# Optimization experiments

Measured on AMD Instinct MI355X. Metric: run time of the kernel, lower is better.

Reference implementation:

```python
"""Hybrid diffusion / flow-matching trunk: one inference step serving two request groups with shared weights.

Layers (DEPTH = 4):
  even layers: one combined input projection -> bidirectional chunked GLA heads (4)
               || bidirectional chunkwise retention heads (4) -> concat -> one output projection
  odd layers : multi-head latent attention (8 heads, low-rank compressed KV, decoupled rotary key)
  every layer: squared-ReLU MLP; sandwich RMSNorm around each sub-layer; adaLN shift/scale/gate
               from SiLU(c) for latent tokens or SiLU(c_ctx) for context tokens.
Context tokens read only context tokens; latent tokens read all context + all latent tokens
(softmax: one softmax over [context keys, latent keys]; scans: latent scan starts from the
final context state of the same direction). Latent positions: 2-D axial rotary on the grid
(row = t // GRID_W, col = t % GRID_W); context carries no position.

Inputs: x_prompt (BATCH, SEQ, D_MODEL); x_sample (DEC_BATCH, DEC_SEQ, D_MODEL);
  cache_ckv (DEC_BATCH, N_ODD, PAST_LEN, KV_LORA); cache_kpe (DEC_BATCH, N_ODD, PAST_LEN, QK_ROPE);
  state_gla (DEC_BATCH, N_EVEN, 2, H_A, DK_A, DV_A); state_ret (DEC_BATCH, N_EVEN, 2, H_B, DK_B, DV_B);
  c (DEC_BATCH, D_MODEL); c_ctx (D_MODEL,); then the weights.
Returns (y_prompt, y_sample, new_ckv, new_kpe, new_state_gla, new_state_ret):
  y_prompt (BATCH, SEQ, D_MODEL), y_sample (DEC_BATCH, DEC_SEQ, D_MODEL),
  new_ckv (BATCH, N_ODD, SEQ, KV_LORA), new_kpe (BATCH, N_ODD, SEQ, QK_ROPE),
  new_state_gla (BATCH, N_EVEN, 2, H_A, DK_A, DV_A), new_state_ret (BATCH, N_EVEN, 2, H_B, DK_B, DV_B)
  (axis 2 of scan states: 0 = forward direction, 1 = backward direction).
"""
import jax, jax.numpy as jnp
from jax import lax
import numpy as np

D_MODEL = 1024
BATCH = 16
SEQ = 256
DEPTH = 4
DEC_BATCH = 8
DEC_SEQ = 2048
PAST_LEN = 256

GRID_W = 64
N_EVEN = (DEPTH + 1) // 2
N_ODD = DEPTH // 2
D_FF = 4 * D_MODEL
EPS = 1e-6
ROPE_BASE = 10000.0
CHUNK = 64
Q_BLOCK = 128
H_A = 4
DK_A = 64
DV_A = 128
GATE_RANK = 16
GATE_NORM = 16.0
H_B = 4
DK_B = 64
DV_B = 128
H_C = 8
Q_LORA = 256
KV_LORA = 256
QK_NOPE = 128
QK_ROPE = 64
V_HEAD_C = 128
A_QK = H_A * DK_A
A_V = H_A * DV_A
B_QK = H_B * DK_B
B_V = H_B * DV_B
EVEN_SPLITS = (A_QK, A_QK, A_V, A_V, 2 * GATE_RANK, B_QK, B_QK, B_V, B_V)
EVEN_IN = 2 * A_QK + 2 * A_V + 2 * GATE_RANK + 2 * B_QK + 2 * B_V
EVEN_OUT = A_V + B_V
ODD_SPLITS = (Q_LORA, KV_LORA, QK_ROPE)
ODD_IN = Q_LORA + KV_LORA + QK_ROPE


def rms_norm(x, g=None):
    xf = x.astype(jnp.float32)
    y = xf * lax.rsqrt(jnp.mean(jnp.square(xf), axis=-1, keepdims=True) + EPS)
    if g is not None:
        y = y * g.astype(jnp.float32)
    return y.astype(x.dtype)


def split_cols(x, sizes):
    return jnp.split(x, np.cumsum(sizes)[:-1].tolist(), axis=-1)


def ada_mod(cond, w_ada, b_ada):
    m = jnp.einsum('bd,de->be', jax.nn.silu(cond), w_ada) + b_ada
    return jnp.split(m[:, None, :], 6, axis=-1)


def pre_norm_mod(x, g, shift, scale):
    return rms_norm(x, g) * (1.0 + scale) + shift


def post_norm_residual(x, y, g, gate):
    return x + gate * rms_norm(y, g)


def sq_relu_mlp(h, w1, w2):
    u = jax.nn.relu(jnp.einsum('bld,df->blf', h, w1))
    return jnp.einsum('blf,fd->bld', jnp.square(u), w2)


def axial_rope(rows, rot_dim):
    row = jnp.repeat(jnp.arange(rows), GRID_W).astype(jnp.float32)
    col = jnp.tile(jnp.arange(GRID_W), rows).astype(jnp.float32)
    n_freq = rot_dim // 4
    inv = ROPE_BASE ** (-jnp.arange(n_freq, dtype=jnp.float32) / n_freq)
    ang = jnp.concatenate([row[:, None] * inv, col[:, None] * inv], axis=-1)
    return jnp.cos(ang), jnp.sin(ang)


def apply_rope(x, cos, sin):
    half = x.shape[-1] // 2
    xf = x.astype(jnp.float32)
    x1, x2 = xf[..., :half], xf[..., half:]
    c, s = cos[None, :, None, :], sin[None, :, None, :]
    return jnp.concatenate([x1 * c - x2 * s, x1 * s + x2 * c], axis=-1).astype(x.dtype)


def chunked_gated_scan(q, k, v, log_a, s0):
    '''S_t = diag(exp(log_a_t)) S_{t-1} + k_t^T v_t ; o_t = q_t S_t, in chunkwise form.
    q, k, log_a (B, L, H, dk); v (B, L, H, dv); s0 (B, H, dk, dv). Returns o (B, L, H, dv), S_final.'''
    nb, L, H, _ = q.shape
    dv = v.shape[-1]
    n = L // CHUNK

    def to_chunks(t):
        t = t.astype(jnp.float32).reshape(nb, n, CHUNK, H, t.shape[-1])
        return jnp.transpose(t, (1, 0, 3, 2, 4))

    qc, kc, vc, gc = to_chunks(q), to_chunks(k), to_chunks(v), to_chunks(log_a)
    causal_in_chunk = jnp.tril(jnp.ones((CHUNK, CHUNK), dtype=bool))

    def step(S, inp):
        qi, ki, vi, gi = inp
        b = jnp.cumsum(gi, axis=2)
        b_last = b[:, :, -1:, :]
        q_dec = qi * jnp.exp(b)
        k_inv = ki * jnp.exp(-b)
        a = jnp.where(causal_in_chunk, jnp.einsum('bhik,bhjk->bhij', q_dec, k_inv), 0.0)
        o = jnp.einsum('bhik,bhkv->bhiv', q_dec, S) + jnp.einsum('bhij,bhjv->bhiv', a, vi)
        k_up = ki * jnp.exp(b_last - b)
        S_new = jnp.exp(b_last[:, :, 0, :])[..., None] * S + jnp.einsum('bhjk,bhjv->bhkv', k_up, vi)
        return S_new, o

    S_fin, oc = lax.scan(step, s0.astype(jnp.float32), (qc, kc, vc, gc))
    o = jnp.transpose(oc, (1, 0, 3, 2, 4)).reshape(nb, L, H, dv)
    return o.astype(q.dtype), S_fin


def bidir_scan(q, k, v, log_a_fwd, log_a_bwd, s_fwd, s_bwd):
    flip = lambda t: jnp.flip(t, axis=1)
    o_f, S_f = chunked_gated_scan(q, k, v, log_a_fwd, s_fwd)
    o_b, S_b = chunked_gated_scan(flip(q), flip(k), flip(v), flip(log_a_bwd), s_bwd)
    return o_f + flip(o_b), S_f, S_b


def even_mixer(h, w_in, w_gk2, b_gk2, gla_norm, ret_decay, w_out, s_gla, s_ret, rope):
    '''GLA heads || retention heads. h (B, L, D); s_gla (B, 2, H_A, DK_A, DV_A); s_ret (B, 2, H_B, DK_B, DV_B).'''
    nb, L, _ = h.shape
    proj = jnp.einsum('bld,de->ble', h, w_in)
    qa, ka, va, ga, gk_lr, qb, kb, vb, gb = split_cols(proj, EVEN_SPLITS)
    qa = qa.reshape(nb, L, H_A, DK_A) * DK_A ** -0.5
    ka = ka.reshape(nb, L, H_A, DK_A)
    va = va.reshape(nb, L, H_A, DV_A)
    gate_pre = jnp.einsum('bldr,drk->bldk', gk_lr.reshape(nb, L, 2, GATE_RANK), w_gk2) + b_gk2
    log_a = (jax.nn.log_sigmoid(gate_pre.astype(jnp.float32)) / GATE_NORM).reshape(nb, L, 2, H_A, DK_A)
    o_a, sa_f, sa_b = bidir_scan(qa, ka, va, log_a[:, :, 0], log_a[:, :, 1], s_gla[:, 0], s_gla[:, 1])
    o_a = rms_norm(o_a, gla_norm).reshape(nb, L, A_V) * jax.nn.silu(ga)
    qb = qb.reshape(nb, L, H_B, DK_B)
    kb = kb.reshape(nb, L, H_B, DK_B) * DK_B ** -0.5
    vb = vb.reshape(nb, L, H_B, DV_B)
    if rope is not None:
        qb, kb = apply_rope(qb, *rope), apply_rope(kb, *rope)
    log_g = -jnp.exp(ret_decay.astype(jnp.float32))
    g_f = jnp.broadcast_to(log_g[0][:, None], (nb, L, H_B, DK_B))
    g_b = jnp.broadcast_to(log_g[1][:, None], (nb, L, H_B, DK_B))
    o_b, sb_f, sb_b = bidir_scan(qb, kb, vb, g_f, g_b, s_ret[:, 0], s_ret[:, 1])
    o_b = rms_norm(o_b).reshape(nb, L, B_V) * jax.nn.silu(gb)
    y = jnp.einsum('ble,ed->bld', jnp.concatenate([o_a, o_b], axis=-1), w_out)
    return y, jnp.stack([sa_f, sa_b], axis=1), jnp.stack([sb_f, sb_b], axis=1)


def blocked_attention(q, k, v):
    nb, Lq, H, dq = q.shape
    dv = v.shape[-1]
    scale = dq ** -0.5
    kf, vf = k.astype(jnp.float32), v.astype(jnp.float32)
    qblocks = jnp.moveaxis(q.reshape(nb, Lq // Q_BLOCK, Q_BLOCK, H, dq), 1, 0)

    def one_block(qi):
        s = jnp.einsum('bqhd,bkhd->bhqk', qi.astype(jnp.float32), kf) * scale
        p = jax.nn.softmax(s, axis=-1)
        return jnp.einsum('bhqk,bkhv->bqhv', p, vf).astype(q.dtype)

    out = lax.map(one_block, qblocks)
    return jnp.moveaxis(out, 0, 1).reshape(nb, Lq, H, dv)


def mla_expand(ckv, kpe, w_kv_b, rope):
    nb, L, _ = ckv.shape
    kv = jnp.einsum('blr,re->ble', ckv, w_kv_b).reshape(nb, L, H_C, QK_NOPE + V_HEAD_C)
    k_pe = kpe[:, :, None, :]
    if rope is not None:
        k_pe = apply_rope(k_pe, *rope)
    k = jnp.concatenate([kv[..., :QK_NOPE], jnp.broadcast_to(k_pe, (nb, L, H_C, QK_ROPE))], axis=-1)
    return k, kv[..., QK_NOPE:]


def mla_mixer(h, w_in, q_a_norm, w_q_b, kv_a_norm, w_kv_b, w_out, rope, ckv_ctx=None, kpe_ctx=None):
    nb, L, _ = h.shape
    q_lat, ckv, kpe = split_cols(jnp.einsum('bld,de->ble', h, w_in), ODD_SPLITS)
    q = jnp.einsum('blr,re->ble', rms_norm(q_lat, q_a_norm), w_q_b).reshape(nb, L, H_C, QK_NOPE + QK_ROPE)
    ckv = rms_norm(ckv, kv_a_norm)
    k, v = mla_expand(ckv, kpe, w_kv_b, rope)
    if rope is not None:
        q = jnp.concatenate([q[..., :QK_NOPE], apply_rope(q[..., QK_NOPE:], *rope)], axis=-1)
    if ckv_ctx is not None:
        k_c, v_c = mla_expand(ckv_ctx, kpe_ctx, w_kv_b, None)
        k = jnp.concatenate([k_c, k], axis=1)
        v = jnp.concatenate([v_c, v], axis=1)
    o = blocked_attention(q, k, v)
    y = jnp.einsum('ble,ed->bld', o.reshape(nb, L, H_C * V_HEAD_C), w_out)
    return y, ckv, kpe


def setup_inputs(seed: int = 0) -> dict:
    key = jax.random.key(seed)
    ks = iter(jax.random.split(key, 32))
    nrm = lambda shape, scale: jax.random.normal(next(ks), shape, jnp.float32) * scale
    gain = lambda shape: 1.0 + nrm(shape, 0.05)
    decay_init = jnp.log(-jnp.log1p(-(2.0 ** (-5.0 - jnp.arange(H_B, dtype=jnp.float32)))))
    return {
        'x_prompt': nrm((BATCH, SEQ, D_MODEL), 1.0),
        'x_sample': nrm((DEC_BATCH, DEC_SEQ, D_MODEL), 1.0),
        'cache_ckv': nrm((DEC_BATCH, N_ODD, PAST_LEN, KV_LORA), 1.0),
        'cache_kpe': nrm((DEC_BATCH, N_ODD, PAST_LEN, QK_ROPE), 1.0),
        'state_gla': nrm((DEC_BATCH, N_EVEN, 2, H_A, DK_A, DV_A), 1.0),
        'state_ret': nrm((DEC_BATCH, N_EVEN, 2, H_B, DK_B, DV_B), 1.0),
        'c': nrm((DEC_BATCH, D_MODEL), 1.0),
        'c_ctx': nrm((D_MODEL,), 1.0),
        'w_ada': nrm((DEPTH, D_MODEL, 6 * D_MODEL), 0.5 * D_MODEL ** -0.5),
        'b_ada': nrm((DEPTH, 6 * D_MODEL), 0.02),
        'norm_mix_pre': gain((DEPTH, D_MODEL)),
        'norm_mix_post': gain((DEPTH, D_MODEL)),
        'norm_mlp_pre': gain((DEPTH, D_MODEL)),
        'norm_mlp_post': gain((DEPTH, D_MODEL)),
        'w_in_even': nrm((N_EVEN, D_MODEL, EVEN_IN), D_MODEL ** -0.5),
        'w_gk2': nrm((N_EVEN, 2, GATE_RANK, A_QK), GATE_RANK ** -0.5),
        'b_gk2': nrm((N_EVEN, 2, A_QK), 0.1),
        'gla_norm': gain((N_EVEN, DV_A)),
        'ret_decay': decay_init + nrm((N_EVEN, 2, H_B), 0.05),
        'w_out_even': nrm((N_EVEN, EVEN_OUT, D_MODEL), EVEN_OUT ** -0.5),
        'w_in_odd': nrm((N_ODD, D_MODEL, ODD_IN), D_MODEL ** -0.5),
        'q_a_norm': gain((N_ODD, Q_LORA)),
        'w_q_b': nrm((N_ODD, Q_LORA, H_C * (QK_NOPE + QK_ROPE)), Q_LORA ** -0.5),
        'kv_a_norm': gain((N_ODD, KV_LORA)),
        'w_kv_b': nrm((N_ODD, KV_LORA, H_C * (QK_NOPE + V_HEAD_C)), KV_LORA ** -0.5),
        'w_out_odd': nrm((N_ODD, H_C * V_HEAD_C, D_MODEL), (H_C * V_HEAD_C) ** -0.5),
        'w_mlp1': nrm((DEPTH, D_MODEL, D_FF), D_MODEL ** -0.5),
        'w_mlp2': nrm((DEPTH, D_FF, D_MODEL), D_FF ** -0.5),
    }


def reference(x_prompt, x_sample, cache_ckv, cache_kpe, state_gla, state_ret, c, c_ctx,
              w_ada, b_ada, norm_mix_pre, norm_mix_post, norm_mlp_pre, norm_mlp_post,
              w_in_even, w_gk2, b_gk2, gla_norm, ret_decay, w_out_even,
              w_in_odd, q_a_norm, w_q_b, kv_a_norm, w_kv_b, w_out_odd,
              w_mlp1, w_mlp2):
    n_lat = x_sample.shape[1]
    rows = n_lat // GRID_W
    rope_ret = axial_rope(rows, DK_B)
    rope_mla = axial_rope(rows, QK_ROPE)
    nb_ctx = x_prompt.shape[0]
    zero_gla = jnp.zeros((nb_ctx, 2, H_A, DK_A, DV_A), jnp.float32)
    zero_ret = jnp.zeros((nb_ctx, 2, H_B, DK_B, DV_B), jnp.float32)

    xc, xl = x_prompt, x_sample
    new_ckv, new_kpe, new_gla, new_ret = [], [], [], []
    for l in range(DEPTH):
        i = l // 2
        sh1c, sc1c, gt1c, sh2c, sc2c, gt2c = ada_mod(c_ctx[None, :], w_ada[l], b_ada[l])
        sh1l, sc1l, gt1l, sh2l, sc2l, gt2l = ada_mod(c, w_ada[l], b_ada[l])
        hc = pre_norm_mod(xc, norm_mix_pre[l], sh1c, sc1c)
        hl = pre_norm_mod(xl, norm_mix_pre[l], sh1l, sc1l)
        if l % 2 == 0:
            ew = (w_in_even[i], w_gk2[i], b_gk2[i], gla_norm[i], ret_decay[i], w_out_even[i])
            yc, sg, sr = even_mixer(hc, *ew, zero_gla, zero_ret, None)
            yl, _, _ = even_mixer(hl, *ew, state_gla[:, i], state_ret[:, i], rope_ret)
            new_gla.append(sg)
            new_ret.append(sr)
        else:
            ow = (w_in_odd[i], q_a_norm[i], w_q_b[i], kv_a_norm[i], w_kv_b[i], w_out_odd[i])
            yc, ckv_c, kpe_c = mla_mixer(hc, *ow, None)
            yl, _, _ = mla_mixer(hl, *ow, rope_mla, cache_ckv[:, i], cache_kpe[:, i])
            new_ckv.append(ckv_c)
            new_kpe.append(kpe_c)
        xc = post_norm_residual(xc, yc, norm_mix_post[l], gt1c)
        xl = post_norm_residual(xl, yl, norm_mix_post[l], gt1l)
        hc = pre_norm_mod(xc, norm_mlp_pre[l], sh2c, sc2c)
        hl = pre_norm_mod(xl, norm_mlp_pre[l], sh2l, sc2l)
        xc = post_norm_residual(xc, sq_relu_mlp(hc, w_mlp1[l], w_mlp2[l]), norm_mlp_post[l], gt2c)
        xl = post_norm_residual(xl, sq_relu_mlp(hl, w_mlp1[l], w_mlp2[l]), norm_mlp_post[l], gt2l)

    return (xc, xl, jnp.stack(new_ckv, axis=1), jnp.stack(new_kpe, axis=1),
            jnp.stack(new_gla, axis=1), jnp.stack(new_ret, axis=1))
```

## Files before the change

kernel.hip:

```cpp
#include <hip/hip_runtime.h>
#include <hip/hip_bf16.h>
#include <cstdio>
#include <cstdint>
namespace pg8 {
#define PG8_LAS __attribute__((address_space(3)))
typedef unsigned short bf16_t;
typedef short bf16x8 __attribute__((ext_vector_type(8)));
typedef float f32x4 __attribute__((ext_vector_type(4)));
typedef unsigned u32x4 __attribute__((ext_vector_type(4)));
constexpr int BM = 256, BK = 64, HALF = 128, HTB = HALF * BK * 2  , STAGE_BYTES = 8 * HTB, NXCD = 8, WGM = 8;

__host__ __device__ __forceinline__ int lds_byte(int r, int c) { const int st = (r >> 4) * 2 + (c >> 5), rr = r & 15, cc = c & 31, ob = rr * 64 + cc * 2; return st * 1024 + (ob ^ (((ob >> 9) & 1) << 5)); }
__host__ __device__ __forceinline__ void stage_rc(int b, int& R, int& C) { const int st = b / 1024, sb = b % 1024, swz = sb ^ (((sb >> 9) & 1) << 5); R = (st >> 1) * 16 + swz / 64; C = (st & 1) * 32 + (swz % 64) / 2; }
__host__ __device__ __forceinline__ int perm32(int rho) { const int n = rho >> 4, i = rho & 15; return 8 * (i >> 2) + 4 * n + (i & 3); }

struct Unit { int pm, pn, ks, kt0, nt; };
struct Gemm { const bf16_t* A; const bf16_t* Bt; int M, N, K; };

struct StaticOrder {
    int nM, nN, nwg, G, c, ntk;
    __host__ __device__ void init(int M, int N, int G_, int c_, int K) { nM = M / BM; nN = N / BM; nwg = nM * nN; G = G_; c = c_; ntk = K / BK; }
    __host__ __device__ bool next(int i, Unit& u) const {
        const long L = (long)i * G + c; if (L >= nwg) return false;
        int wgid = (int)L; { const int q = nwg / NXCD, r = nwg % NXCD, xcd = wgid % NXCD, off = wgid / NXCD; wgid = (xcd < r ? xcd * (q + 1) : r * (q + 1) + (xcd - r) * q) + off; }
        const int nig = WGM * nN, gid = wgid / nig, fm = gid * WGM, gsz = (nM - fm) < WGM ? (nM - fm) : WGM;
        u.pm = fm + ((wgid % nig) % gsz); u.pn = (wgid % nig) / gsz; u.ks = -1; u.kt0 = 0; u.nt = ntk; return true;
    }
    __device__ __forceinline__ void a_ready(const Unit&) const {}
    __device__ __forceinline__ void done(const Unit&) const {}
};


struct TailSplitOrder {
    int c, ntk, mode;
    __device__ void init(int c_, int K, int mode_) { c = c_; ntk = K / BK; mode = mode_; }
    __device__ bool next(int i, Unit& u) const {
        const int xcd = c & 7, j = c >> 3;
        const int round = mode == 2 ? i + 1 : i;
        if (round == 0) { u.pm = xcd * 8 + (j & 7); u.pn = j >> 3; u.ks = -1; u.kt0 = 0; u.nt = ntk; return true; }
        if (round == 1 && mode != 1) { u.pm = 64 + xcd * 2 + (j & 1); u.pn = (j >> 1) & 3; u.ks = j >> 3; u.nt = ntk >> 2; u.kt0 = u.ks * u.nt; return true; }
        return false;
    }
    __device__ __forceinline__ void a_ready(const Unit&) const {}
    __device__ __forceinline__ void done(const Unit&) const {}
};

typedef float f32x2c_t __attribute__((ext_vector_type(2))); typedef __bf16 bf16x2c_t __attribute__((ext_vector_type(2)));
__device__ __forceinline__ unsigned cvt_pk_bf16(float lo, float hi) { f32x2c_t v = {lo, hi}; bf16x2c_t b = __builtin_convertvector(v, bf16x2c_t); return __builtin_bit_cast(unsigned, b); }

template <int ACT> struct EpiBf16 {
    static constexpr bool PERM = true, AFTER_DRAIN = false;
    bf16_t* O; int ldc;
    __device__ __forceinline__ void operator()(const f32x4 (&acc)[2][2][4][2], const Unit& u, int wr, int wc, int fr, int fq) const {
        const int row0 = u.pm * BM + wr * 64 + fr; const int col0 = u.pn * BM + wc * 32 + 8 * fq;
#pragma unroll
        for (int ai = 0; ai < 2; ++ai)
#pragma unroll
            for (int m = 0; m < 4; ++m) { bf16_t* rowp = O + (size_t)(row0 + ai * HALF + m * 16) * ldc + col0;
#pragma unroll
                for (int bj = 0; bj < 2; ++bj) { f32x4 v0 = acc[ai][bj][m][0], v1 = acc[ai][bj][m][1];
                    if (ACT == 1) {
#pragma unroll
                        for (int j = 0; j < 4; ++j) { const float a = fmaxf(v0[j], 0.f), b = fmaxf(v1[j], 0.f); v0[j] = a * a; v1[j] = b * b; } }
                    u32x4 w; w.x = cvt_pk_bf16(v0[0], v0[1]); w.y = cvt_pk_bf16(v0[2], v0[3]); w.z = cvt_pk_bf16(v1[0], v1[1]); w.w = cvt_pk_bf16(v1[2], v1[3]);
                    *(u32x4*)(rowp + bj * HALF) = w; } }
    }
};
struct EpiYsplit {
    static constexpr bool PERM = true, AFTER_DRAIN = false;
    bf16_t* Y; float* SL;
    __device__ __forceinline__ void operator()(const f32x4 (&acc)[2][2][4][2], const Unit& u, int wr, int wc, int fr, int fq) const {
        const int row0 = u.pm * BM + wr * 64 + fr; const int col0 = u.pn * BM + wc * 32 + 8 * fq;
        if (u.ks < 0) {
#pragma unroll
            for (int ai = 0; ai < 2; ++ai)
#pragma unroll
                for (int m = 0; m < 4; ++m) { bf16_t* rowp = Y + (size_t)(row0 + ai * HALF + m * 16) * 1024 + col0;
#pragma unroll
                    for (int bj = 0; bj < 2; ++bj) { const f32x4 v0 = acc[ai][bj][m][0], v1 = acc[ai][bj][m][1];
                        u32x4 w; w.x = cvt_pk_bf16(v0[0], v0[1]); w.y = cvt_pk_bf16(v0[2], v0[3]); w.z = cvt_pk_bf16(v1[0], v1[1]); w.w = cvt_pk_bf16(v1[2], v1[3]);
                        *(u32x4*)(rowp + bj * HALF) = w; } }
        } else {
            float* base = SL + (size_t)u.ks * (4096 * 1024);
#pragma unroll
            for (int ai = 0; ai < 2; ++ai)
#pragma unroll
                for (int m = 0; m < 4; ++m) { float* rowp = base + (size_t)(row0 - 16384 + ai * HALF + m * 16) * 1024 + col0;
#pragma unroll
                    for (int bj = 0; bj < 2; ++bj) { *(f32x4*)(rowp + bj * HALF) = acc[ai][bj][m][0]; *(f32x4*)(rowp + bj * HALF + 4) = acc[ai][bj][m][1]; } }
        }
    }
};
struct EpiOddIn {
    static constexpr bool PERM = false, AFTER_DRAIN = true;
    bf16_t* QN; bf16_t* ACKV; float* KPERAW; float* out_ckv; float* out_kpe; const float* gq; const float* gkv; int li;
    __device__ __forceinline__ void fused(f32x4 (&acc)[2][2][4][2], const Unit& u, int wr, int wc, int fr, int fq, PG8_LAS unsigned char* lds, int wid, int lane) const {
        PG8_LAS float* P = (PG8_LAS float*)lds;
        if (u.pn < 2) {
#pragma unroll
            for (int ai = 0; ai < 2; ++ai)
#pragma unroll
                for (int m = 0; m < 4; ++m) { float s = 0.f;
#pragma unroll
                    for (int bj = 0; bj < 2; ++bj)
#pragma unroll
                        for (int n = 0; n < 2; ++n) { const f32x4 x = acc[ai][bj][m][n]; s += (x[0] * x[0] + x[1] * x[1]) + (x[2] * x[2] + x[3] * x[3]); }
                    s += __shfl_xor(s, 16); s += __shfl_xor(s, 32);
                    if (fq == 0) P[(ai * HALF + wr * 64 + m * 16 + fr) * 4 + wc] = s; }
        }
        asm volatile("s_waitcnt lgkmcnt(0)" ::: "memory"); __builtin_amdgcn_s_barrier(); asm volatile("" ::: "memory");
        if (u.pn < 2) {
            const float* gv = u.pn == 0 ? gq : gkv;
#pragma unroll
            for (int ai = 0; ai < 2; ++ai)
#pragma unroll
                for (int m = 0; m < 4; ++m) { const int r = ai * HALF + wr * 64 + m * 16 + fr; const int grow = u.pm * BM + r;
                    const float tot = (P[r * 4 + 0] + P[r * 4 + 1]) + (P[r * 4 + 2] + P[r * 4 + 3]);
                    const float rstd = 1.0f / sqrtf(tot * (1.0f / 256.0f) + 1e-6f);
                    const int drow = grow < 4096 ? grow : 4096 + ((grow - 4096) >> 11) * 2304 + 256 + ((grow - 4096) & 2047);
#pragma unroll
                    for (int bj = 0; bj < 2; ++bj)
#pragma unroll
                        for (int n = 0; n < 2; ++n) { const int col = bj * HALF + wc * 32 + n * 16 + 4 * fq; const f32x4 g = *(const f32x4*)(gv + col);
                            const f32x4 v = acc[ai][bj][m][n] * rstd * g;
                            unsigned long long w = (unsigned long long)cvt_pk_bf16(v[0], v[1]) | ((unsigned long long)cvt_pk_bf16(v[2], v[3]) << 32);
                            if (u.pn == 0) *(unsigned long long*)(QN + (size_t)grow * 256 + col) = w;
                            else { *(unsigned long long*)(ACKV + (size_t)drow * 256 + col) = w;
                                   if (grow < 4096) *(f32x4*)(out_ckv + ((size_t)((grow >> 8) * 2 + li) * 256 + (grow & 255)) * 256 + col) = v; } } }
        } else if (wc < 2) {
#pragma unroll
            for (int ai = 0; ai < 2; ++ai)
#pragma unroll
                for (int m = 0; m < 4; ++m) { const int r = ai * HALF + wr * 64 + m * 16 + fr; const int grow = u.pm * BM + r;
#pragma unroll
                    for (int n = 0; n < 2; ++n) { const int col = wc * 32 + n * 16 + 4 * fq; const f32x4 v = acc[ai][0][m][n];
                        *(f32x4*)(KPERAW + (size_t)grow * 64 + col) = v;
                        if (grow < 4096) *(f32x4*)(out_kpe + ((size_t)((grow >> 8) * 2 + li) * 256 + (grow & 255)) * 64 + col) = v; } }
        }
    }
};

template <class Epi, class Sched, bool ALIGN_EPI = false, bool SP2 = false>
__device__ __forceinline__ void gemm_phase(PG8_LAS unsigned char* lds, const Gemm g, const Sched& S, const Epi& E, const int tid) {
    const int  wid = __builtin_amdgcn_readfirstlane(tid >> 6), lane = tid & 63, wr = wid >> 2, wc = wid & 3, fr = lane & 15, fq = lane >> 4;
    const int K = g.K;
    unsigned voffA[2], voffB[2];
#pragma unroll
    for (int i = 0; i < 2; ++i) { int R, C; stage_rc(tid * 16 + i * 8192, R, C); const int Rb = Epi::PERM ? ((R & ~31) + perm32(R & 31)) : R;
        voffA[i] = (unsigned)(R * K + C) * 2u; voffB[i] = (unsigned)(Rb * K + C) * 2u; }
    const size_t kstep = (size_t)(BK * 2);
    const size_t hstep = (size_t)HALF * K * 2;
    const size_t tstep = 2 * hstep;
    const unsigned ldsw = (unsigned)wid * 1024u;
    const int aoff = lds_byte(wr * 64 + fr, fq * 8), boff = lds_byte(wc * 32 + fr, fq * 8);
#define PG8_SA(b, h) (((b) * 2 + (h)) * HTB)
#define PG8_SB(b, h) ((4 + (b) * 2 + (h)) * HTB)
#define PG8_STAGE(bufoff, gbase, voff) do { _Pragma("unroll") for (int _i = 0; _i < 2; ++_i) \
        __builtin_amdgcn_global_load_lds((const unsigned*)((const char*)(gbase) + (voff)[_i]), (PG8_LAS unsigned*)(lds + (bufoff) + ldsw + _i * 8192), 16, 0, 0); } while (0)
#define PG8_LDA(dst, b, h) do { _Pragma("unroll") for (int m = 0; m < 4; ++m) _Pragma("unroll") for (int k = 0; k < 2; ++k) dst[m][k] = *(const PG8_LAS bf16x8*)(lds + PG8_SA(b, h) + aoff + m * 2048 + k * 1024); } while (0)
#define PG8_LDB(dst, b, h) do { _Pragma("unroll") for (int n = 0; n < 2; ++n) _Pragma("unroll") for (int k = 0; k < 2; ++k) dst[n][k] = *(const PG8_LAS bf16x8*)(lds + PG8_SB(b, h) + boff + n * 2048 + k * 1024); } while (0)
#define PG8_MMA(ai, bj, At, Bt) do { __builtin_amdgcn_s_setprio(1); _Pragma("unroll") for (int m = 0; m < 4; ++m) _Pragma("unroll") for (int n = 0; n < 2; ++n) _Pragma("unroll") for (int k = 0; k < 2; ++k) \
        acc[ai][bj][m][n] = __builtin_amdgcn_mfma_f32_16x16x32_bf16(Bt[n][k], At[m][k], acc[ai][bj][m][n], 0, 0, 0); __builtin_amdgcn_s_setprio(0); } while (0)
#define PG8_WAIT_V(n) asm volatile("s_waitcnt vmcnt(" #n ")" ::: "memory")
#define PG8_WAIT_L(n) asm volatile("s_waitcnt lgkmcnt(" #n ")" ::: "memory")
#define PG8_BAR __builtin_amdgcn_s_barrier()
#define PG8_SCHED __builtin_amdgcn_sched_barrier(0)
    Unit cur, nxt; int ui = 0;
    if (!S.next(0, cur)) return;
    f32x4 acc[2][2][4][2];
#pragma unroll
    for (int a = 0; a < 2; ++a)
#pragma unroll
        for (int b = 0; b < 2; ++b)
#pragma unroll
            for (int m = 0; m < 4; ++m)
#pragma unroll
                for (int n = 0; n < 2; ++n) acc[a][b][m][n] = (f32x4){0.f, 0.f, 0.f, 0.f};
    bf16x8 At[4][2], B0[2][2], B1[2][2];
    const char* cA = (const char*)g.A + (size_t)cur.pm * tstep + (size_t)cur.kt0 * kstep; const char* cB = (const char*)g.Bt + (size_t)cur.pn * tstep + (size_t)cur.kt0 * kstep;
    S.a_ready(cur);
    if constexpr (SP2) {
        PG8_STAGE(PG8_SB(0, 0), cB, voffB); PG8_STAGE(PG8_SB(0, 1), cB + hstep, voffB); PG8_STAGE(PG8_SA(0, 0), cA, voffA); PG8_STAGE(PG8_SA(0, 1), cA + hstep, voffA);
        if (wr == 1) PG8_BAR;
        PG8_WAIT_V(2); PG8_BAR;
        PG8_STAGE(PG8_SB(1, 0), cB + kstep, voffB); PG8_STAGE(PG8_SA(1, 0), cA + kstep, voffA); PG8_STAGE(PG8_SB(1, 1), cB + hstep + kstep, voffB);
        PG8_WAIT_V(6); PG8_BAR;
    } else {
        PG8_STAGE(PG8_SB(0, 0), cB, voffB); PG8_STAGE(PG8_SA(0, 0), cA, voffA); PG8_STAGE(PG8_SB(0, 1), cB + hstep, voffB); PG8_STAGE(PG8_SA(0, 1), cA + hstep, voffA);
        if (wr == 1) PG8_BAR;
        PG8_WAIT_V(4); PG8_BAR;
        PG8_STAGE(PG8_SB(1, 0), cB + kstep, voffB); PG8_STAGE(PG8_SA(1, 0), cA + kstep, voffA); PG8_STAGE(PG8_SB(1, 1), cB + hstep + kstep, voffB);
        PG8_WAIT_V(6); PG8_BAR;
    }
    for (;;) {
        const bool has_next = S.next(ui + 1, nxt);
        const char* nA = has_next ? (const char*)g.A + (size_t)nxt.pm * tstep + (size_t)nxt.kt0 * kstep : cA; const char* nB = has_next ? (const char*)g.Bt + (size_t)nxt.pn * tstep + (size_t)nxt.kt0 * kstep : cB;
        const int nt = cur.nt;
        for (int t = 0; t < nt; t += 2) {
            const bool last = (t == nt - 2);
            const char* a1 = cA + (size_t)(t + 1) * kstep;
            const char* a2 = last ? nA : cA + (size_t)(t + 2) * kstep; const char* b2 = last ? nB : cB + (size_t)(t + 2) * kstep;
            const char* a3 = a2 + kstep; const char* b3 = b2 + kstep;
            if (last && has_next) S.a_ready(nxt);
            if constexpr (SP2) {
            PG8_LDB(B0, 0, 0); PG8_LDB(B1, 0, 1); PG8_SCHED; PG8_LDA(At, 0, 0); PG8_STAGE(PG8_SA(1, 1), a1 + hstep, voffA);
            PG8_WAIT_V(8); PG8_WAIT_L(0); PG8_BAR; PG8_MMA(0, 0, At, B0); PG8_MMA(0, 1, At, B1); PG8_BAR; PG8_SCHED;
            PG8_LDA(At, 0, 1); PG8_STAGE(PG8_SB(0, 0), b2, voffB); PG8_STAGE(PG8_SB(0, 1), b2 + hstep, voffB); PG8_STAGE(PG8_SA(0, 0), a2, voffA);
            PG8_WAIT_V(8); PG8_WAIT_L(0); PG8_BAR; PG8_MMA(1, 0, At, B0); PG8_MMA(1, 1, At, B1); PG8_BAR; PG8_SCHED;
            PG8_LDB(B0, 1, 0); PG8_LDB(B1, 1, 1); PG8_SCHED; PG8_LDA(At, 1, 0); PG8_STAGE(PG8_SA(0, 1), a2 + hstep, voffA);
            PG8_WAIT_V(8); PG8_WAIT_L(0); PG8_BAR; PG8_MMA(0, 0, At, B0); PG8_MMA(0, 1, At, B1); PG8_BAR; PG8_SCHED;
            PG8_LDA(At, 1, 1); PG8_STAGE(PG8_SB(1, 0), b3, voffB); PG8_STAGE(PG8_SB(1, 1), b3 + hstep, voffB); PG8_STAGE(PG8_SA(1, 0), a3, voffA);
            PG8_WAIT_V(8); PG8_WAIT_L(0); PG8_BAR; PG8_MMA(1, 0, At, B0); PG8_MMA(1, 1, At, B1); PG8_BAR; PG8_SCHED;
            } else {
            PG8_LDB(B0, 0, 0); PG8_SCHED; PG8_LDA(At, 0, 0); PG8_STAGE(PG8_SA(1, 1), a1 + hstep, voffA);
            PG8_WAIT_L(8); PG8_BAR; PG8_WAIT_L(0); PG8_MMA(0, 0, At, B0); PG8_BAR; PG8_SCHED;
            PG8_LDB(B1, 0, 1); PG8_STAGE(PG8_SB(0, 0), b2, voffB);
            PG8_BAR; PG8_WAIT_L(0); PG8_MMA(0, 1, At, B1); PG8_BAR;
            PG8_LDA(At, 0, 1); PG8_STAGE(PG8_SA(0, 0), a2, voffA);
            PG8_BAR; PG8_WAIT_L(0); PG8_MMA(1, 0, At, B0); PG8_BAR; PG8_SCHED;
            PG8_STAGE(PG8_SB(0, 1), b2 + hstep, voffB);
            PG8_WAIT_V(6); PG8_BAR; PG8_MMA(1, 1, At, B1); PG8_BAR;
            PG8_LDB(B0, 1, 0); PG8_SCHED; PG8_LDA(At, 1, 0); PG8_STAGE(PG8_SA(0, 1), a2 + hstep, voffA);
            PG8_WAIT_L(8); PG8_BAR; PG8_WAIT_L(0); PG8_MMA(0, 0, At, B0); PG8_BAR; PG8_SCHED;
            PG8_LDB(B1, 1, 1); PG8_STAGE(PG8_SB(1, 0), b3, voffB);
            PG8_BAR; PG8_WAIT_L(0); PG8_MMA(0, 1, At, B1); PG8_BAR;
            PG8_LDA(At, 1, 1); PG8_STAGE(PG8_SA(1, 0), a3, voffA);
            PG8_BAR; PG8_WAIT_L(0); PG8_MMA(1, 0, At, B0); PG8_BAR; PG8_SCHED;
            PG8_STAGE(PG8_SB(1, 1), b3 + hstep, voffB);
            PG8_WAIT_V(6); PG8_BAR; PG8_MMA(1, 1, At, B1); PG8_BAR;
            }
        }
        if constexpr (ALIGN_EPI) { if (wr == 0) PG8_BAR; }
        if constexpr (!Epi::AFTER_DRAIN) { E(acc, cur, wr, wc, fr, fq); S.done(cur); }
        if (!has_next) break;
#pragma unroll
        for (int a = 0; a < 2; ++a)
#pragma unroll
            for (int b = 0; b < 2; ++b)
#pragma unroll
                for (int m = 0; m < 4; ++m)
#pragma unroll
                    for (int n = 0; n < 2; ++n) acc[a][b][m][n] = (f32x4){0.f, 0.f, 0.f, 0.f};
        cur = nxt; cA = nA; cB = nB; ++ui;
        if constexpr (ALIGN_EPI) { if (wr == 1) PG8_BAR; }
    }
    PG8_WAIT_V(0);
    if constexpr (!ALIGN_EPI) { if (wr == 0) PG8_BAR; }
    PG8_BAR;
    if constexpr (Epi::AFTER_DRAIN) { E.fused(acc, cur, wr, wc, fr, fq, lds, wid, lane); S.done(cur); }
#undef PG8_SA
#undef PG8_SB
#undef PG8_STAGE
#undef PG8_LDA
#undef PG8_LDB
#undef PG8_MMA
#undef PG8_WAIT_V
#undef PG8_WAIT_L
#undef PG8_BAR
#undef PG8_SCHED
}
}

constexpr int NWAVES = 8;
constexpr int D = 1024, FF = 4096, M_CTX = 4096, M_LAT = 16384, M = M_CTX + M_LAT;
constexpr int L_LAT = 2048, L_CTX = 256, PAST = 256, LKV = PAST + L_LAT;
constexpr int MKV = M_CTX + 8 * LKV;
constexpr int EVEN_N = 3104, EVEN_NP = 3328, ODD_N = 576, ODD_NP = 768;
constexpr float EPS = 1e-6f;
constexpr int PC_QA = 0, PC_KA = 256, PC_VA = 512, PC_GA = 1024, PC_QB = 1536, PC_KB = 1792, PC_VB = 2048, PC_GB = 2560, PC_GK = 3072;
constexpr size_t OUT_Y = 0, OUT_CKV = 20971520, OUT_KPE = 23068672, OUT_SGLA = 23592960, OUT_SRET = 25690112;

constexpr size_t MiB = 1u << 20;
constexpr size_t WS_CTL = 0, CTL_ZERO_BYTES = 64 * 1024;
constexpr size_t WS_MOD = 1 * MiB;
constexpr size_t WS_ROPE = 2 * MiB;
constexpr size_t WS_SS = 3 * MiB;
constexpr size_t WS_KPE = 5 * MiB;
constexpr size_t WS_ACKV = 11 * MiB;
constexpr size_t WS_WINE = 35 * MiB;
constexpr size_t WS_WOUTE = 48 * MiB;
constexpr size_t WS_WINO = 52 * MiB;
constexpr size_t WS_WQB = 55 * MiB;
constexpr size_t WS_WKVB = 57 * MiB;
constexpr size_t WS_WOUTO = 59 * MiB;
constexpr size_t WS_W1 = 63 * MiB;
constexpr size_t WS_W2 = 95 * MiB;
constexpr size_t WS_HB = 127 * MiB;
constexpr size_t WS_Y = 167 * MiB;
constexpr size_t WS_BIG = 207 * MiB;
constexpr size_t WS_Q = WS_BIG, WS_KV = WS_BIG + 60 * MiB, WS_QN = WS_BIG + 148 * MiB;
constexpr size_t WS_END = 367 * MiB;

constexpr int RING_BYTES = 131072;
constexpr int LDS_MISC = 155648;
constexpr int LDS_BYTES = 163840;

#define GAS __attribute__((address_space(1)))
#define LAS __attribute__((address_space(3)))
typedef unsigned short bf16;
typedef unsigned v4u __attribute__((ext_vector_type(4)));
typedef unsigned v2u __attribute__((ext_vector_type(2)));
typedef float f32x4 __attribute__((ext_vector_type(4)));
typedef float f32x16 __attribute__((ext_vector_type(16)));
typedef short bf16x8 __attribute__((ext_vector_type(8)));
typedef short s16x4 __attribute__((ext_vector_type(4)));
#define LDS_WAIT() asm volatile("s_waitcnt lgkmcnt(0)" ::: "memory")
#define VM_WAIT() asm volatile("s_waitcnt vmcnt(0)" ::: "memory")
typedef float f32x2_t __attribute__((ext_vector_type(2))); typedef __bf16 bf16x2_t __attribute__((ext_vector_type(2)));
__device__ __forceinline__ unsigned pk2(float lo, float hi) { f32x2_t v = {lo, hi}; bf16x2_t b = __builtin_convertvector(v, bf16x2_t); return __builtin_bit_cast(unsigned, b); }
__device__ __forceinline__ unsigned f2bf(float f) { return pk2(f, f) & 0xffffu; }
__device__ __forceinline__ float bflo(unsigned w) { return __builtin_bit_cast(float, w << 16); }
__device__ __forceinline__ float bfhi(unsigned w) { return __builtin_bit_cast(float, w & 0xffff0000u); }
__device__ __forceinline__ float wave_sum(float v) {
#pragma unroll
    for (int o = 1; o < 64; o <<= 1) v += __shfl_xor(v, o);
    return v;
}
__device__ __forceinline__ float siluf(float x) { return x * __builtin_amdgcn_rcpf(1.0f + __expf(-x)); }

#define XB_TMO      128
#define XB_XCNT(j)  (256  + 64 * (j))
#define XB_XSUB(j)  (1280 + 64 * (j))
#define XB_XGEN(j)  (2304 + 64 * (j))
#define XB_TOP      3328
#define XB_TOPGEN   3392
#define XCD_BAR_WORDS 3456
#define XB_SPIN_CAP (1u << 20)
__device__ __forceinline__ unsigned xb_ld(unsigned* p)              { return __hip_atomic_load(p, __ATOMIC_RELAXED, __HIP_MEMORY_SCOPE_AGENT); }
__device__ __forceinline__ unsigned xb_add(unsigned* p, unsigned v) { return __hip_atomic_fetch_add(p, v, __ATOMIC_RELAXED, __HIP_MEMORY_SCOPE_AGENT); }
__device__ __forceinline__ unsigned xb_xcc_id() { return (unsigned)__builtin_amdgcn_s_getreg((3 << 11) | 20) & 0xFu; }
#define XB_SPIN(cond, bar) do { unsigned _sp = 0; while (cond) { __builtin_amdgcn_s_sleep(1); \
    if ((++_sp & 255u) == 0u) { if (xb_ld(&(bar)[XB_TMO])) break; if (_sp > XB_SPIN_CAP) { atomicAdd(&(bar)[XB_TMO], 1u); break; } } } } while (0)
struct XcdBarrier { unsigned* bar; unsigned x; volatile LAS unsigned* st; };
__device__ __forceinline__ XcdBarrier xcd_barrier_post(unsigned* bar, volatile LAS unsigned* st) {
    XcdBarrier b; b.bar = bar; b.x = xb_xcc_id(); b.st = st;
    if (threadIdx.x == 0) (void)xb_add(&bar[XB_XCNT(b.x)], 1u);
    return b;
}
__device__ __forceinline__ void xcd_barrier_complete(unsigned* bar, unsigned x, unsigned& nloc, unsigned& nx) {
    const unsigned G = gridDim.x * gridDim.y * gridDim.z;
    unsigned sum, cnt, mine, sp = 0u;
    for (;;) {
        sum = 0u; cnt = 0u; mine = 0u;
#pragma unroll
        for (unsigned j = 0; j < 16; ++j) { const unsigned c = xb_ld(&bar[XB_XCNT(j)]); sum += c; cnt += (c > 0u) ? 1u : 0u; mine = (j == x) ? c : mine; }
        if (sum == G) break;
        __builtin_amdgcn_s_sleep(1);
        if ((++sp & 255u) == 0u) { if (xb_ld(&bar[XB_TMO])) break; if (sp > XB_SPIN_CAP) { atomicAdd(&bar[XB_TMO], 1u); break; } }
    }
    nloc = mine > 0u ? mine : 1u; nx = cnt > 0u ? cnt : 1u;
}
__device__ __forceinline__ void xcd_barrier(const XcdBarrier& b) {
    asm volatile("s_waitcnt vmcnt(0)" ::: "memory");
    __syncthreads();
    if (threadIdx.x == 0) {
        unsigned* bar = b.bar;
        __builtin_amdgcn_s_waitcnt(0);
        unsigned nloc = b.st[0], nx = b.st[1];
        if (nloc == 0u) { xcd_barrier_complete(bar, b.x, nloc, nx); b.st[0] = nloc; b.st[1] = nx; }
        const unsigned old = xb_add(&bar[XB_XSUB(b.x)], 1u);
        const unsigned gen = old / nloc;
        if (old + 1u == (gen + 1u) * nloc) {
            __builtin_amdgcn_fence(__ATOMIC_RELEASE, "agent");
            asm volatile("s_waitcnt vmcnt(0)" ::: "memory");
            const unsigned og = xb_add(&bar[XB_TOP], 1u);
            const unsigned tg = og / nx;
            if (og + 1u == (tg + 1u) * nx) xb_add(&bar[XB_TOPGEN], 1u);
            else XB_SPIN(xb_ld(&bar[XB_TOPGEN]) == tg, bar);
            __builtin_amdgcn_fence(__ATOMIC_ACQUIRE, "agent");
            xb_add(&bar[XB_XGEN(b.x)], 1u);
            asm volatile("s_waitcnt vmcnt(0)" ::: "memory");
        } else {
            XB_SPIN(xb_ld(&bar[XB_XGEN(b.x)]) == gen, bar);
            __builtin_amdgcn_fence(__ATOMIC_ACQUIRE, "agent");
            asm volatile("s_waitcnt vmcnt(0)" ::: "memory");
        }
    }
    __syncthreads();
}

struct Params { const float* in[28]; float* out; unsigned char* ws; int ph_lo, ph_hi, use_bar, pad; };
enum { I_XP = 0, I_XS, I_CCKV, I_CKPE, I_SGLA, I_SRET, I_C, I_CCTX, I_WADA, I_BADA, I_NMIXPRE, I_NMIXPOST, I_NMLPPRE, I_NMLPPOST,
       I_WINE, I_WGK2, I_BGK2, I_GLAN, I_RDEC, I_WOUTE, I_WINO, I_QAN, I_WQB, I_KVAN, I_WKVB, I_WOUTO, I_W1, I_W2 };
struct Frame { LAS unsigned char* lds; int tid, lane, wave, vcu, G, bid; };
constexpr int LDS_PT = LDS_MISC + 256;
__device__ __forceinline__ const void* ldp(LAS unsigned char* lds, int i) {
    const volatile LAS unsigned* p = (const volatile LAS unsigned*)(lds + LDS_PT) + 2 * i;
    const unsigned lo = __builtin_amdgcn_readfirstlane(p[0]), hi = __builtin_amdgcn_readfirstlane(p[1]);
    return (const void*)(const GAS void*)(((unsigned long long)hi << 32) | lo);
}
#define PIN(i) ((const float*)ldp(F.lds, (i)))
#define POUT ((float*)ldp(F.lds, 28))
#define PWS ((unsigned char*)ldp(F.lds, 29))

__device__ __forceinline__ void p0_transpose_item(const float* W, int K, int N, bf16* WT, int kb, int n0, int dn0, LAS float* scr, int lane) {
    const int k0 = 64 * kb;
#pragma unroll 8
    for (int i = 0; i < 32; ++i) { const int kk = 2 * i + (lane >> 5); scr[kk * 33 + (lane & 31)] = W[(size_t)(k0 + kk) * N + n0 + (lane & 31)]; }
    LDS_WAIT(); asm volatile("" ::: "memory");
    const int c = lane & 7;
#pragma unroll
    for (int j = 0; j < 4; ++j) { const int n = (lane >> 3) + 8 * j; const LAS float* s = scr + (8 * c) * 33 + n;
        v4u o; o.x = pk2(s[0 * 33], s[1 * 33]); o.y = pk2(s[2 * 33], s[3 * 33]); o.z = pk2(s[4 * 33], s[5 * 33]); o.w = pk2(s[6 * 33], s[7 * 33]);
        *(GAS v4u*)(WT + (size_t)(dn0 + n) * K + k0 + 8 * c) = o; }
    LDS_WAIT(); asm volatile("" ::: "memory");
}
__device__ __forceinline__ int even_col_map(int n0) { return n0 < 1536 ? n0 : (n0 < 1568 ? 3072 + (n0 - 1536) : n0 - 32); }

__device__ __forceinline__ void p0_prologue(Frame& F, const Params& P) {
    unsigned char* ws = PWS;
    LAS float* scr = (LAS float*)(F.lds + F.wave * 16384);
    const int gw = F.vcu * NWAVES + F.wave, NGW = F.G * NWAVES;
    {
        LAS float* S = (LAS float*)(F.lds);
        LAS float* R = (LAS float*)(F.lds + 40960);
        { const float* cp_ = PIN(I_C); const float* cc_ = PIN(I_CCTX);
          for (int i = F.tid; i < 9 * 1024; i += 512) { const int n = i >> 10, d = i & 1023; const float cv = n < 8 ? cp_[n * 1024 + d] : cc_[d]; S[i] = siluf(cv); } }
        const float* wada_ = PIN(I_WADA); const float* bada_ = PIN(I_BADA);
        __syncthreads();
        for (int u = F.vcu; u < 256; u += F.G) {
            const int l = u >> 6, cb = (u & 63) * 96;
            if (F.tid < 384) {
                const int c4 = (F.tid % 24) * 4, part = F.tid / 24;
                const float* Wp = wada_ + ((size_t)l * 1024 + part * 64) * 6144 + cb + c4;
                f32x4 a[9];
#pragma unroll
                for (int n = 0; n < 9; ++n) a[n] = (f32x4){0.f, 0.f, 0.f, 0.f};
#pragma unroll 4
                for (int d = 0; d < 64; ++d) { const f32x4 w = *(const f32x4*)(Wp + (size_t)d * 6144);
#pragma unroll
                    for (int n = 0; n < 9; ++n) a[n] += w * S[n * 1024 + part * 64 + d]; }
#pragma unroll
                for (int n = 0; n < 9; ++n) *(LAS f32x4*)(R + (part * 9 + n) * 96 + c4) = a[n];
            }
            __syncthreads();
            for (int i = F.tid; i < 9 * 96; i += 512) { const int n = i / 96, c = i % 96; float s = 0.f;
#pragma unroll
                for (int p = 0; p < 16; ++p) s += R[(p * 9 + n) * 96 + c];
                ((float*)(ws + WS_MOD))[((size_t)l * 9 + n) * 6144 + cb + c] = s + bada_[l * 6144 + cb + c]; }
            __syncthreads();
        }
    }
    {
        int it = gw;
        const int I_E = (1024 / 64) * (EVEN_N / 32), I_OE = 16 * 32, I_O = 16 * (ODD_N / 32), I_QB = 4 * 48, I_KVB = 4 * 64, I_M1 = 16 * 128, I_M2 = 64 * 32;
        const int T_E = 2 * I_E, T_OE = 2 * I_OE, T_O = 2 * I_O, T_QB = 2 * I_QB, T_KVB = 2 * I_KVB, T_OO = 2 * I_OE, T_M1 = 4 * I_M1, T_M2 = 4 * I_M2;
        const int TOTAL = T_E + T_OE + T_O + T_QB + T_KVB + T_OO + T_M1 + T_M2;
        for (; it < TOTAL; it += NGW) {
            int r = it;
            if (r < T_E) { const int l = r / I_E, q = r % I_E, nb = EVEN_N / 32, kb = q / nb, n0 = (q % nb) * 32;
                p0_transpose_item(PIN(I_WINE) + (size_t)l * 1024 * EVEN_N, 1024, EVEN_N, (bf16*)(ws + WS_WINE) + (size_t)l * EVEN_NP * 1024, kb, n0, even_col_map(n0), scr, F.lane); continue; } r -= T_E;
            if (r < T_OE) { const int l = r / I_OE, q = r % I_OE, kb = q / 32, n0 = (q % 32) * 32;
                p0_transpose_item(PIN(I_WOUTE) + (size_t)l * 1024 * 1024, 1024, 1024, (bf16*)(ws + WS_WOUTE) + (size_t)l * 1024 * 1024, kb, n0, n0, scr, F.lane); continue; } r -= T_OE;
            if (r < T_O) { const int l = r / I_O, q = r % I_O, nb = ODD_N / 32, kb = q / nb, n0 = (q % nb) * 32;
                p0_transpose_item(PIN(I_WINO) + (size_t)l * 1024 * ODD_N, 1024, ODD_N, (bf16*)(ws + WS_WINO) + (size_t)l * ODD_NP * 1024, kb, n0, n0, scr, F.lane); continue; } r -= T_O;
            if (r < T_QB) { const int l = r / I_QB, q = r % I_QB, kb = q / 48, n0 = (q % 48) * 32;
                p0_transpose_item(PIN(I_WQB) + (size_t)l * 256 * 1536, 256, 1536, (bf16*)(ws + WS_WQB) + (size_t)l * 1536 * 256, kb, n0, n0, scr, F.lane); continue; } r -= T_QB;
            if (r < T_KVB) { const int l = r / I_KVB, q = r % I_KVB, kb = q / 64, n0 = (q % 64) * 32;
                p0_transpose_item(PIN(I_WKVB) + (size_t)l * 256 * 2048, 256, 2048, (bf16*)(ws + WS_WKVB) + (size_t)l * 2048 * 256, kb, n0, n0, scr, F.lane); continue; } r -= T_KVB;
            if (r < T_OO) { const int l = r / I_OE, q = r % I_OE, kb = q / 32, n0 = (q % 32) * 32;
                p0_transpose_item(PIN(I_WOUTO) + (size_t)l * 1024 * 1024, 1024, 1024, (bf16*)(ws + WS_WOUTO) + (size_t)l * 1024 * 1024, kb, n0, n0, scr, F.lane); continue; } r -= T_OO;
            if (r < T_M1) { const int l = r / I_M1, q = r % I_M1, kb = q / 128, n0 = (q % 128) * 32;
                p0_transpose_item(PIN(I_W1) + (size_t)l * 1024 * 4096, 1024, 4096, (bf16*)(ws + WS_W1) + (size_t)l * 4096 * 1024, kb, n0, n0, scr, F.lane); continue; } r -= T_M1;
            { const int l = r / I_M2, q = r % I_M2, kb = q / 32, n0 = (q % 32) * 32;
                p0_transpose_item(PIN(I_W2) + (size_t)l * 4096 * 1024, 4096, 1024, (bf16*)(ws + WS_W2) + (size_t)l * 1024 * 4096, kb, n0, n0, scr, F.lane); }
        }
    }
    const int gt = F.vcu * 512 + F.tid, NGT = F.G * 512;
    for (int i = gt; i < 2 * 224 * 128; i += NGT) { const int l = i / (224 * 128), q = i % (224 * 128); *(GAS v4u*)((bf16*)(ws + WS_WINE) + ((size_t)l * EVEN_NP + EVEN_N) * 1024 + (size_t)q * 8) = (v4u){0u, 0u, 0u, 0u}; }
    for (int i = gt; i < 2 * 192 * 128; i += NGT) { const int l = i / (192 * 128), q = i % (192 * 128); *(GAS v4u*)((bf16*)(ws + WS_WINO) + ((size_t)l * ODD_NP + ODD_N) * 1024 + (size_t)q * 8) = (v4u){0u, 0u, 0u, 0u}; }
    const float* cckv_ = PIN(I_CCKV); const float* ckpe_ = PIN(I_CKPE);
    for (int i = gt; i < 8 * 2 * 256 * 32; i += NGT) { const int c8 = i & 31, t = (i >> 5) & 255, li = (i >> 13) & 1, b = i >> 14;
        const float* s = cckv_ + (size_t)i * 8; const f32x4 a = *(const f32x4*)s, c = *(const f32x4*)(s + 4);
        *(GAS v4u*)((bf16*)(ws + WS_ACKV) + ((size_t)li * MKV + 4096 + b * LKV + t) * 256 + c8 * 8) = (v4u){pk2(a[0], a[1]), pk2(a[2], a[3]), pk2(c[0], c[1]), pk2(c[2], c[3])}; }
    for (int i = gt; i < 8 * 2 * 256 * 8; i += NGT) { const int c8 = i & 7, t = (i >> 3) & 255, li = (i >> 11) & 1, b = i >> 12;
        const float* s = ckpe_ + (size_t)i * 8; const f32x4 a = *(const f32x4*)s, c = *(const f32x4*)(s + 4);
        *(GAS v4u*)((bf16*)(ws + WS_KPE) + ((size_t)li * MKV + 4096 + b * LKV + t) * 64 + c8 * 8) = (v4u){pk2(a[0], a[1]), pk2(a[2], a[3]), pk2(c[0], c[1]), pk2(c[2], c[3])}; }
    for (int i = gt; i < 2048 * 32; i += NGT) { const int t = i >> 5, j = i & 31; const float inv = powf(10000.0f, -(float)(j & 15) / 16.0f);
        const float ang = (float)(j < 16 ? (t >> 6) : (t & 63)) * inv;
        ((float*)(ws + WS_ROPE))[i] = cosf(ang); ((float*)(ws + WS_ROPE))[65536 + i] = sinf(ang); }
}

__device__ __forceinline__ void row_pass(Frame& F, const float* xa, const float* xb, float* xout, const bf16* Y, const float* SL, const float* g_post, const float* gate,
                                         const float* g_pre, const float* scale, const float* shift, bf16* H, bool has_post, bool has_pre) {
    const int gw = F.vcu * NWAVES + F.wave, NGW = F.G * NWAVES, l4 = F.lane * 4;
    for (int row = gw; row < M; row += NGW) {
        const int n = row < M_CTX ? 8 : ((row - M_CTX) >> 11);
        const float* xr = row < M_CTX ? xa + (size_t)row * D : xb + (size_t)(row - M_CTX) * D;
        f32x4 v[4];
#pragma unroll
        for (int j = 0; j < 4; ++j) v[j] = *(const f32x4*)(xr + l4 + 256 * j);
        if (has_post) {
            f32x4 yv[4];
            if (row < 16384) {
#pragma unroll
                for (int j = 0; j < 4; ++j) { const v2u yw = *(const v2u*)(Y + (size_t)row * D + l4 + 256 * j); yv[j] = (f32x4){bflo(yw.x), bfhi(yw.x), bflo(yw.y), bfhi(yw.y)}; }
            } else {
                const float* sp = SL + (size_t)(row - 16384) * D + l4;
#pragma unroll
                for (int j = 0; j < 4; ++j) yv[j] = (*(const f32x4*)(sp + 256 * j) + *(const f32x4*)(sp + 4194304 + 256 * j)) + (*(const f32x4*)(sp + 2 * 4194304 + 256 * j) + *(const f32x4*)(sp + 3 * 4194304 + 256 * j));
            }
            float s = 0.f;
#pragma unroll
            for (int j = 0; j < 4; ++j) s += (yv[j][0] * yv[j][0] + yv[j][1] * yv[j][1]) + (yv[j][2] * yv[j][2] + yv[j][3] * yv[j][3]);
            const float rstd = __builtin_amdgcn_rsqf(wave_sum(s) * (1.0f / 1024.0f) + EPS);
#pragma unroll
            for (int j = 0; j < 4; ++j) { const int c = l4 + 256 * j;
                const f32x4 gp = *(const f32x4*)(g_post + c), gt = *(const f32x4*)(gate + (size_t)n * 6144 + c);
                v[j] = v[j] + gt * ((yv[j] * rstd) * gp);
                *(f32x4*)(xout + (size_t)row * D + c) = v[j]; }
        }
        if (has_pre) {
            float s = 0.f;
#pragma unroll
            for (int j = 0; j < 4; ++j) s += (v[j][0] * v[j][0] + v[j][1] * v[j][1]) + (v[j][2] * v[j][2] + v[j][3] * v[j][3]);
            const float rstd = __builtin_amdgcn_rsqf(wave_sum(s) * (1.0f / 1024.0f) + EPS);
#pragma unroll
            for (int j = 0; j < 4; ++j) { const int c = l4 + 256 * j;
                const f32x4 gp = *(const f32x4*)(g_pre + c), sc = *(const f32x4*)(scale + (size_t)n * 6144 + c), sh = *(const f32x4*)(shift + (size_t)n * 6144 + c);
                const f32x4 h = ((v[j] * rstd) * gp) * (1.0f + sc) + sh;
                *(v2u*)(H + (size_t)row * D + c) = (v2u){pk2(h[0], h[1]), pk2(h[2], h[3])}; }
        }
    }
}

__device__ __forceinline__ int crow(int r, int hi) { return (r & 3) + 8 * (r >> 2) + 4 * hi; }
__device__ __forceinline__ unsigned cvtpk(float lo, float hi) { return pk2(lo, hi); }
#define SBAR() __builtin_amdgcn_sched_barrier(0)
__device__ __forceinline__ int vst_row(int k, int NB) { const int kk = (k & ~0xC) | ((k & 4) << 1) | ((k & 8) >> 1); return (kk >> 3) * NB * 512 + (kk & 7) * 64; }
__device__ __forceinline__ int vst(int k, int c, int NB) { return vst_row(k, NB) + (c >> 5) * 512 + (c & 31) * 2; }
__device__ __forceinline__ int v_rd_base(int lane) { return ((lane & 3) << 3) | (((lane >> 2) & 3) << 6) | (((lane >> 4) & 1) << 5) | (((lane >> 5) & 1) << 8); }
template <int OFF> __device__ __forceinline__ s16x4 tr_read(unsigned vb) { s16x4 r; asm volatile("ds_read_b64_tr_b16 %0, %1 offset:%2" : "=&v"(r) : "v"(vb), "i"(OFF) : "memory"); return r; }
#define PKF(L, H) ((bf16x8){L[0], L[1], L[2], L[3], H[0], H[1], H[2], H[3]})
#define PK4(P, BASE, OUT) do { unsigned a0_ = cvtpk(P[BASE + 0], P[BASE + 1]), a1_ = cvtpk(P[BASE + 2], P[BASE + 3]);   \
    unsigned b0_ = cvtpk(P[BASE + 4], P[BASE + 5]), b1_ = cvtpk(P[BASE + 6], P[BASE + 7]);                              \
    auto r0_ = __builtin_amdgcn_permlane32_swap(a0_, b0_, false, false); auto r1_ = __builtin_amdgcn_permlane32_swap(a1_, b1_, false, false); \
    v4u w_ = {r0_[0], r1_[0], r0_[1], r1_[1]}; OUT = __builtin_bit_cast(bf16x8, w_); } while (0)
__device__ __forceinline__ float logsig(float x) { return fminf(x, 0.f) - __logf(1.0f + __expf(-fabsf(x))); }

constexpr int SC_QD = 0, SC_KI = 8192, SC_VT = 16384, SC_ST = 32768, SC_BT = 49152, SC_GK = 65536, SC_TOT = 69632, SC_DL = 71680, SC_W2 = 71936;
__device__ __forceinline__ void scan_phase(Frame& F, const Params& P, int li) {
    unsigned char* ws = PWS;
    const bf16* PROJ = (const bf16*)(ws + WS_BIG);
    const float* ROPE = (const float*)(ws + WS_ROPE);
    LAS unsigned char* G = F.lds;
    const unsigned gaddr = (unsigned)(uintptr_t)G;
    const int ri = F.wave >> 2, dq = F.wave & 3;
    for (int u0 = F.bid; u0 < 256; u0 += F.G) for (int kk_ = 0; kk_ < (u0 < 128 ? 1 : 2); ++kk_) {
        __syncthreads();
        const bool lat = u0 < 128; const int u = lat ? u0 : 2 * (u0 - 128) + kk_;
        const int sb = u >> 4, hh = (u >> 1) & 7, dir = u & 1;
        const int L = lat ? L_LAT : L_CTX, row0 = lat ? M_CTX + sb * L_LAT : sb * L_CTX, NC = L / 64;
        const bool gla = hh < 4; const int h = hh & 3;
        const int qc = (gla ? PC_QA : PC_QB) + h * 64, kc = (gla ? PC_KA : PC_KB) + h * 64, vc = (gla ? PC_VA : PC_VB) + h * 128, gkc = PC_GK + dir * 16;
        bf16* OUT = (bf16*)(ws + (dir == 0 ? WS_Y : WS_HB));
        const float* rdec_p = PIN(I_RDEC); const float* wgk2_p = PIN(I_WGK2); const float* bgk2_p = PIN(I_BGK2);
        const float lgr = gla ? 0.f : -__expf(rdec_p[(li * 2 + dir) * 4 + h]);
        f32x16 sacc;
        { int t0_ = F.tid; asm volatile("" : "+v"(t0_)); const int lane = t0_ & 63, r32 = lane & 31, hi = lane >> 5;
          if (gla) { LAS float* W2 = (LAS float*)(G + SC_W2);
              for (int i = t0_; i < 16 * 64; i += 512) W2[i] = wgk2_p[((size_t)(li * 2 + dir) * 16 + (i >> 6)) * 256 + h * 64 + (i & 63)];
              if (t0_ < 64) W2[1024 + t0_] = bgk2_p[(li * 2 + dir) * 256 + h * 64 + t0_]; }
          else if (t0_ < 64) ((LAS float*)(G + SC_DL))[t0_] = __expf(64.0f * lgr);
          const float* S0 = (gla ? PIN(I_SGLA) : PIN(I_SRET)) + ((size_t)((sb * 2 + li) * 2 + dir) * 4 + h) * 8192;
          if (lat) {
#pragma unroll
              for (int r = 0; r < 16; ++r) sacc[r] = S0[(32 * ri + crow(r, hi)) * 128 + 32 * dq + r32];
          } else sacc = f32x16{};
#pragma unroll
          for (int r = 0; r < 16; r += 2) { const unsigned w = pk2(sacc[r], sacc[r + 1]);
              LAS unsigned char* sp_ = G + SC_ST + (hi + 4 * ri) * 2048 + dq * 512 + r32 * 2 + ((r >> 3) & 1) * 4096 + ((r & 3) + 4 * ((r >> 2) & 1)) * 64;
              *(LAS unsigned short*)sp_ = (unsigned short)w; *(LAS unsigned short*)(sp_ + 64) = (unsigned short)(w >> 16); } }
        v2u pq0, pq1, pk0, pk1; v4u pv0, pv1; unsigned pgk = 0;
#define SC_TOK(s, i) (dir == 0 ? 64 * (s) + (i) : L - 1 - (64 * (s) + (i)))
#define SC_LOAD(s) do { const unsigned ro_ = (unsigned)(row0 + SC_TOK(s, sti)) * (unsigned)(EVEN_NP * 2); const char* pc_ = (const char*)PROJ; \
        pq0 = *(const v2u*)(pc_ + (ro_ + (unsigned)(qc + 4 * c4) * 2u)); pq1 = *(const v2u*)(pc_ + (ro_ + (unsigned)(qc + 32 + 4 * c4) * 2u)); \
        pk0 = *(const v2u*)(pc_ + (ro_ + (unsigned)(kc + 4 * c4) * 2u)); pk1 = *(const v2u*)(pc_ + (ro_ + (unsigned)(kc + 32 + 4 * c4) * 2u)); \
        pv0 = *(const v4u*)(pc_ + (ro_ + (unsigned)(vc + 16 * c4) * 2u)); pv1 = *(const v4u*)(pc_ + (ro_ + (unsigned)(vc + 16 * c4 + 8) * 2u)); \
        if (gla) pgk = *(const unsigned*)(pc_ + (ro_ + (unsigned)(gkc + 2 * c4) * 2u)); } while (0)
        { int t0_ = F.tid; asm volatile("" : "+v"(t0_)); const int sti = t0_ >> 3, c4 = t0_ & 7; SC_LOAD(0); }
        for (int s = 0; s < NC; ++s) {
            int tid_o = F.tid; asm volatile("" : "+v"(tid_o));
            const int lane = tid_o & 63, r32 = lane & 31, hi = lane >> 5, sti = tid_o >> 3, c4 = tid_o & 7;
            const int tok = SC_TOK(s, sti);
            if (gla) {
                { LAS float* GK = (LAS float*)(G + SC_GK) + sti * 16 + 2 * c4; GK[0] = bflo(pgk); GK[1] = bfhi(pgk); }
                LDS_WAIT(); __syncthreads();
                const int k = tid_o & 63, tq = tid_o >> 6; float cs[8]; float run = 0.f;
                float w2[16]; const LAS float* W2 = (const LAS float*)(G + SC_W2);
#pragma unroll
                for (int r = 0; r < 16; ++r) w2[r] = W2[r * 64 + k];
                const float bias2 = W2[1024 + k];
#pragma unroll
                for (int j = 0; j < 8; ++j) { const LAS f32x4* gp = (const LAS f32x4*)((LAS float*)(G + SC_GK) + (8 * tq + j) * 16);
                    const f32x4 g0 = gp[0], g1 = gp[1], g2 = gp[2], g3 = gp[3];
                    float a = bias2;
                    a += g0[0] * w2[0] + g0[1] * w2[1] + g0[2] * w2[2] + g0[3] * w2[3];
                    a += g1[0] * w2[4] + g1[1] * w2[5] + g1[2] * w2[6] + g1[3] * w2[7];
                    a += g2[0] * w2[8] + g2[1] * w2[9] + g2[2] * w2[10] + g2[3] * w2[11];
                    a += g3[0] * w2[12] + g3[1] * w2[13] + g3[2] * w2[14] + g3[3] * w2[15];
                    run += logsig(a) * (1.0f / 16.0f); cs[j] = run; }
                ((LAS float*)(G + SC_TOT))[tq * 64 + k] = run;
                LDS_WAIT(); __syncthreads();
                float pre = 0.f;
#pragma unroll
                for (int q = 0; q < 7; ++q) { const float tv = ((LAS float*)(G + SC_TOT))[q * 64 + k]; pre += (q < tq) ? tv : 0.f; }
#pragma unroll
                for (int j = 0; j < 8; ++j) ((LAS float*)(G + SC_BT))[(8 * tq + j) * 64 + k] = pre + cs[j];
                if (tq == 7) ((LAS float*)(G + SC_DL))[k] = __expf(pre + cs[7]);
                LDS_WAIT(); __syncthreads();
            } else { __syncthreads(); }
            {
                float q[8], kk[8];
                q[0] = bflo(pq0.x); q[1] = bfhi(pq0.x); q[2] = bflo(pq0.y); q[3] = bfhi(pq0.y); q[4] = bflo(pq1.x); q[5] = bfhi(pq1.x); q[6] = bflo(pq1.y); q[7] = bfhi(pq1.y);
                kk[0] = bflo(pk0.x); kk[1] = bfhi(pk0.x); kk[2] = bflo(pk0.y); kk[3] = bfhi(pk0.y); kk[4] = bflo(pk1.x); kk[5] = bfhi(pk1.x); kk[6] = bflo(pk1.y); kk[7] = bfhi(pk1.y);
                if (gla) {
                    const f32x4 x0 = *(const LAS f32x4*)((LAS float*)(G + SC_BT) + sti * 64 + 4 * c4), x1 = *(const LAS f32x4*)((LAS float*)(G + SC_BT) + sti * 64 + 32 + 4 * c4);
#pragma unroll
                    for (int e = 0; e < 4; ++e) { const float e0 = __expf(x0[e]), e1 = __expf(x1[e]);
                        q[e] *= 0.125f * e0; kk[e] *= __builtin_amdgcn_rcpf(e0); q[4 + e] *= 0.125f * e1; kk[4 + e] *= __builtin_amdgcn_rcpf(e1); }
                } else {
                    if (lat) {
                        const float* cp = ROPE + (size_t)tok * 32 + 4 * c4; const f32x4 cv = *(const f32x4*)cp, sv = *(const f32x4*)(cp + 65536);
#pragma unroll
                        for (int e = 0; e < 4; ++e) { const float c = cv[e], sn = sv[e];
                            const float q1 = q[e], q2 = q[4 + e]; q[e] = q1 * c - q2 * sn; q[4 + e] = q1 * sn + q2 * c;
                            const float k1 = kk[e], k2 = kk[4 + e]; kk[e] = k1 * c - k2 * sn; kk[4 + e] = k1 * sn + k2 * c; }
                    }
                    const float bb = (float)(sti + 1) * lgr, eb = __expf(bb), ek = 0.125f * __builtin_amdgcn_rcpf(eb);
#pragma unroll
                    for (int e = 0; e < 8; ++e) { q[e] *= eb; kk[e] *= ek; }
                }
                *(LAS v2u*)(G + SC_QD + vst(sti, 4 * c4, 2)) = (v2u){pk2(q[0], q[1]), pk2(q[2], q[3])};
                *(LAS v2u*)(G + SC_QD + vst(sti, 32 + 4 * c4, 2)) = (v2u){pk2(q[4], q[5]), pk2(q[6], q[7])};
                *(LAS v2u*)(G + SC_KI + vst(sti, 4 * c4, 2)) = (v2u){pk2(kk[0], kk[1]), pk2(kk[2], kk[3])};
                *(LAS v2u*)(G + SC_KI + vst(sti, 32 + 4 * c4, 2)) = (v2u){pk2(kk[4], kk[5]), pk2(kk[6], kk[7])};
                *(LAS v4u*)(G + SC_VT + vst(sti, 16 * c4, 4)) = pv0; *(LAS v4u*)(G + SC_VT + vst(sti, 16 * c4 + 8, 4)) = pv1;
            }
            LDS_WAIT(); __syncthreads();
            if (s + 1 < NC) SC_LOAD(s + 1);
            bf16x8 qf[4]; bf16x8 pa0, pa1, pa2, pa3;
            { const int qb_ = vst_row(32 * ri + r32, 2) + 16 * hi;
              qf[0] = *(const LAS bf16x8*)(G + SC_QD + qb_); qf[1] = *(const LAS bf16x8*)(G + SC_QD + qb_ + 32); qf[2] = *(const LAS bf16x8*)(G + SC_QD + qb_ + 512); qf[3] = *(const LAS bf16x8*)(G + SC_QD + qb_ + 544); }
            { f32x16 p0 = {}, p1 = {};
              const int kb0 = vst_row(r32, 2) + 16 * hi, kb1 = vst_row(32 + r32, 2) + 16 * hi;
              { const bf16x8 a0 = *(const LAS bf16x8*)(G + SC_KI + kb0), a1 = *(const LAS bf16x8*)(G + SC_KI + kb0 + 32), a2 = *(const LAS bf16x8*)(G + SC_KI + kb0 + 512), a3 = *(const LAS bf16x8*)(G + SC_KI + kb0 + 544);
                p0 = __builtin_amdgcn_mfma_f32_32x32x16_bf16(a0, qf[0], p0, 0, 0, 0); p0 = __builtin_amdgcn_mfma_f32_32x32x16_bf16(a1, qf[1], p0, 0, 0, 0);
                p0 = __builtin_amdgcn_mfma_f32_32x32x16_bf16(a2, qf[2], p0, 0, 0, 0); p0 = __builtin_amdgcn_mfma_f32_32x32x16_bf16(a3, qf[3], p0, 0, 0, 0); }
              if (ri == 1) {
                  const bf16x8 c0 = *(const LAS bf16x8*)(G + SC_KI + kb1), c1 = *(const LAS bf16x8*)(G + SC_KI + kb1 + 32), c2 = *(const LAS bf16x8*)(G + SC_KI + kb1 + 512), c3 = *(const LAS bf16x8*)(G + SC_KI + kb1 + 544);
                  p1 = __builtin_amdgcn_mfma_f32_32x32x16_bf16(c0, qf[0], p1, 0, 0, 0); p1 = __builtin_amdgcn_mfma_f32_32x32x16_bf16(c1, qf[1], p1, 0, 0, 0);
                  p1 = __builtin_amdgcn_mfma_f32_32x32x16_bf16(c2, qf[2], p1, 0, 0, 0); p1 = __builtin_amdgcn_mfma_f32_32x32x16_bf16(c3, qf[3], p1, 0, 0, 0); }
#pragma unroll
              for (int r = 0; r < 16; ++r) { const bool keep = crow(r, hi) <= r32; if (ri == 0) { p0[r] = keep ? p0[r] : 0.f; } else { p1[r] = keep ? p1[r] : 0.f; } }
              PK4(p0, 0, pa0); PK4(p0, 8, pa1); PK4(p1, 0, pa2); PK4(p1, 8, pa3); }
            const unsigned vb = gaddr + SC_VT + v_rd_base(lane) + dq * 512, sbv = gaddr + SC_ST + v_rd_base(lane) + dq * 512;
#define SC_FR4(dst, base) do { const s16x4 l0_ = tr_read<0>(base), h0_ = tr_read<2048>(base), l1_ = tr_read<4096>(base), h1_ = tr_read<4096 + 2048>(base); \
              const s16x4 l2_ = tr_read<8192>(base), h2_ = tr_read<8192 + 2048>(base), l3_ = tr_read<12288>(base), h3_ = tr_read<12288 + 2048>(base); \
              asm volatile("s_waitcnt lgkmcnt(0)" ::: "memory"); SBAR(); \
              dst[0] = PKF(l0_, h0_); dst[1] = PKF(l1_, h1_); dst[2] = PKF(l2_, h2_); dst[3] = PKF(l3_, h3_); } while (0)
            bf16x8 vf_[4];
            { bf16x8 sf_[4]; SC_FR4(vf_, vb); SC_FR4(sf_, sbv); f32x16 o_ = {};
              o_ = __builtin_amdgcn_mfma_f32_32x32x16_bf16(pa0, vf_[0], o_, 0, 0, 0); o_ = __builtin_amdgcn_mfma_f32_32x32x16_bf16(pa1, vf_[1], o_, 0, 0, 0);
              if (ri == 1) { o_ = __builtin_amdgcn_mfma_f32_32x32x16_bf16(pa2, vf_[2], o_, 0, 0, 0); o_ = __builtin_amdgcn_mfma_f32_32x32x16_bf16(pa3, vf_[3], o_, 0, 0, 0); }
              o_ = __builtin_amdgcn_mfma_f32_32x32x16_bf16(qf[0], sf_[0], o_, 0, 0, 0); o_ = __builtin_amdgcn_mfma_f32_32x32x16_bf16(qf[1], sf_[1], o_, 0, 0, 0);
              o_ = __builtin_amdgcn_mfma_f32_32x32x16_bf16(qf[2], sf_[2], o_, 0, 0, 0); o_ = __builtin_amdgcn_mfma_f32_32x32x16_bf16(qf[3], sf_[3], o_, 0, 0, 0);
              char* dst_ = (char*)OUT;
#pragma unroll
              for (int r = 0; r < 16; r += 2) { const int i_ = 32 * ri + crow(r, hi); const int t_ = SC_TOK(s, i_); const unsigned w_ = pk2(o_[r], o_[r + 1]);
                  const unsigned a_ = (unsigned)(row0 + t_) * (unsigned)(D * 2) + (unsigned)(hh * 128 + 32 * dq + r32) * 2u;
                  *(bf16*)(dst_ + a_) = (bf16)w_; *(bf16*)(dst_ + (dir == 0 ? a_ + (unsigned)(D * 2) : a_ - (unsigned)(D * 2))) = (bf16)(w_ >> 16); } }
            __syncthreads();
            { const unsigned kt = gaddr + SC_KI + v_rd_base(lane) + ri * 512;
              bf16x8 kf[4];
              { const s16x4 l0_ = tr_read<0>(kt), h0_ = tr_read<1024>(kt), l1_ = tr_read<2048>(kt), h1_ = tr_read<2048 + 1024>(kt), l2_ = tr_read<4096>(kt), h2_ = tr_read<4096 + 1024>(kt), l3_ = tr_read<6144>(kt), h3_ = tr_read<6144 + 1024>(kt);
                asm volatile("s_waitcnt lgkmcnt(0)" ::: "memory"); SBAR();
                kf[0] = PKF(l0_, h0_); kf[1] = PKF(l1_, h1_); kf[2] = PKF(l2_, h2_); kf[3] = PKF(l3_, h3_); }
#pragma unroll
              for (int ks = 0; ks < 4; ++ks) sacc = __builtin_amdgcn_mfma_f32_32x32x16_bf16(kf[ks], vf_[ks], sacc, 0, 0, 0);
              const int stb_ = (hi + 4 * ri) * 2048 + dq * 512 + r32 * 2;
#pragma unroll
              for (int r = 0; r < 16; r += 2) { const int dk = 32 * ri + crow(r, hi); const float dl0 = ((LAS float*)(G + SC_DL))[dk], dl1 = ((LAS float*)(G + SC_DL))[dk + 1];
                  sacc[r] *= dl0; sacc[r + 1] *= dl1; const unsigned w_ = pk2(sacc[r], sacc[r + 1]);
                  LAS unsigned char* sp_ = G + SC_ST + stb_ + ((r >> 3) & 1) * 4096 + ((r & 3) + 4 * ((r >> 2) & 1)) * 64;
                  *(LAS unsigned short*)sp_ = (unsigned short)w_; *(LAS unsigned short*)(sp_ + 64) = (unsigned short)(w_ >> 16); } }
        }
        if (!lat) { int l2 = F.lane; asm volatile("" : "+v"(l2)); const int r32 = l2 & 31, hi = l2 >> 5; float* SO = POUT + (gla ? OUT_SGLA : OUT_SRET) + ((size_t)((sb * 2 + li) * 2 + dir) * 4 + h) * 8192;
#pragma unroll
            for (int r = 0; r < 16; ++r) SO[(32 * ri + crow(r, hi)) * 128 + 32 * dq + r32] = sacc[r]; }
    }
#undef SC_TOK
#undef SC_LOAD
#undef SC_FR4
}
__device__ __forceinline__ void scan_combine(Frame& F, const Params& P, int li) {
    unsigned char* ws = PWS;
    const char* PROJ = (const char*)(ws + WS_BIG); const char* OF = (const char*)(ws + WS_Y); char* OB = (char*)(ws + WS_HB);
    const int gw = F.vcu * NWAVES + F.wave, NGW = F.G * NWAVES, lane = F.lane, hh = lane >> 3, dv = (lane & 7) * 16;
    f32x4 gn[4];
    { const float* gp_ = PIN(I_GLAN) + li * 128 + dv;
#pragma unroll
      for (int j = 0; j < 4; ++j) gn[j] = hh < 4 ? *(const f32x4*)(gp_ + 4 * j) : (f32x4){1.f, 1.f, 1.f, 1.f}; }
    const unsigned gcol = (unsigned)((hh < 4 ? PC_GA : PC_GB) + (hh & 3) * 128 + dv) * 2u, ocol = (unsigned)(hh * 128 + dv) * 2u;
    for (int row = gw; row < M; row += 2 * NGW) {
        v4u a[2][2], b[2][2], g[2][2];
#pragma unroll
        for (int i = 0; i < 2; ++i) { const int r_ = row + i * NGW; if (r_ < M) {
            const unsigned off = (unsigned)r_ * (unsigned)(D * 2) + ocol, goff = (unsigned)r_ * (unsigned)(EVEN_NP * 2) + gcol;
            a[i][0] = *(const v4u*)(OF + off); a[i][1] = *(const v4u*)(OF + off + 16); b[i][0] = *(const v4u*)(OB + off); b[i][1] = *(const v4u*)(OB + off + 16);
            g[i][0] = *(const v4u*)(PROJ + goff); g[i][1] = *(const v4u*)(PROJ + goff + 16); } }
#pragma unroll
        for (int i = 0; i < 2; ++i) { const int r_ = row + i * NGW; if (r_ < M) {
            const unsigned off = (unsigned)r_ * (unsigned)(D * 2) + ocol;
            float x[16], gg[16];
#pragma unroll
            for (int hf = 0; hf < 2; ++hf)
#pragma unroll
                for (int e = 0; e < 4; ++e) { x[8 * hf + 2 * e] = bflo(a[i][hf][e]) + bflo(b[i][hf][e]); x[8 * hf + 2 * e + 1] = bfhi(a[i][hf][e]) + bfhi(b[i][hf][e]);
                    gg[8 * hf + 2 * e] = bflo(g[i][hf][e]); gg[8 * hf + 2 * e + 1] = bfhi(g[i][hf][e]); }
            float ss = 0.f;
#pragma unroll
            for (int e = 0; e < 16; ++e) ss += x[e] * x[e];
            ss += __shfl_xor(ss, 1); ss += __shfl_xor(ss, 2); ss += __shfl_xor(ss, 4);
            const float rstd = __builtin_amdgcn_rsqf(ss * (1.0f / 128.0f) + EPS);
#pragma unroll
            for (int e = 0; e < 16; ++e) x[e] = x[e] * rstd * gn[e >> 2][e & 3] * siluf(gg[e]);
            *(v4u*)(OB + off) = (v4u){pk2(x[0], x[1]), pk2(x[2], x[3]), pk2(x[4], x[5]), pk2(x[6], x[7])};
            *(v4u*)(OB + off + 16) = (v4u){pk2(x[8], x[9]), pk2(x[10], x[11]), pk2(x[12], x[13]), pk2(x[14], x[15])}; } }
    }
}

__device__ __forceinline__ void kpe_pass(Frame& F, const Params& P, int li) {
    unsigned char* ws = PWS;
    const float* KR = (const float*)(ws + WS_Y); const float* ROPE = (const float*)(ws + WS_ROPE);
    bf16* KPE = (bf16*)(ws + WS_KPE) + (size_t)li * MKV * 64;
    const int gt = F.vcu * 512 + F.tid, NGT = F.G * 512;
    for (int i = gt; i < M * 4; i += NGT) {
        const int row = i >> 2, c8 = i & 3;
        const float* s = KR + (size_t)row * 64 + 8 * c8;
        f32x4 a0 = *(const f32x4*)s, a1 = *(const f32x4*)(s + 4), b0 = *(const f32x4*)(s + 32), b1 = *(const f32x4*)(s + 36);
        int drow = row;
        if (row >= M_CTX) { const int lb = (row - M_CTX) >> 11, t = (row - M_CTX) & 2047; drow = M_CTX + lb * LKV + PAST + t;
            const float* cp = ROPE + (size_t)t * 32 + 8 * c8; const float* sp = cp + 65536;
            const f32x4 c0 = *(const f32x4*)cp, c1 = *(const f32x4*)(cp + 4), s0 = *(const f32x4*)sp, s1 = *(const f32x4*)(sp + 4);
            const f32x4 x0 = a0 * c0 - b0 * s0, x1 = a1 * c1 - b1 * s1, y0 = a0 * s0 + b0 * c0, y1 = a1 * s1 + b1 * c1;
            a0 = x0; a1 = x1; b0 = y0; b1 = y1; }
        bf16* d = KPE + (size_t)drow * 64 + 8 * c8;
        *(v4u*)d = (v4u){pk2(a0[0], a0[1]), pk2(a0[2], a0[3]), pk2(a1[0], a1[1]), pk2(a1[2], a1[3])};
        *(v4u*)(d + 32) = (v4u){pk2(b0[0], b0[1]), pk2(b0[2], b0[3]), pk2(b1[0], b1[1]), pk2(b1[2], b1[3])};
    }
}

constexpr float ATT_SCALE = 0.07216878364870322f;
constexpr float ATT_THR = 8.f;
constexpr int AT_V = 0, AT_KN = 32768, AT_KP = 65536, AT_WS = 81920, AT_VB = 16384, AT_KNB = 16384, AT_KPB = 8192;
#define KSWZ(row, colB) ((row) * 256 + ((colB) ^ (((row) & 7) << 4)))
#define KPSWZ(row, colB) ((row) * 128 + ((colB) ^ (((row) & 7) << 4)))
__device__ __forceinline__ void at_partialSM(f32x16& p0, f32x16& p1, float& m_reg, float& mn, float& alpha) {
    constexpr float C = ATT_SCALE * 1.4426950408889634f;
    float pmax = p0[0];
#pragma unroll
    for (int r = 1; r < 16; ++r) pmax = fmaxf(pmax, p0[r]);
#pragma unroll
    for (int r = 0; r < 16; ++r) pmax = fmaxf(pmax, p1[r]);
    { auto rr = __builtin_amdgcn_permlane32_swap(__float_as_uint(pmax), __float_as_uint(pmax), false, false); pmax = fmaxf(__uint_as_float(rr[0]), __uint_as_float(rr[1])); }
    if (__builtin_expect(__all(pmax - m_reg <= ATT_THR / ATT_SCALE), 1)) { mn = m_reg; alpha = 1.f; }
    else { mn = fmaxf(m_reg, pmax); alpha = __builtin_amdgcn_exp2f((m_reg - mn) * C); m_reg = mn; }
    const float mnC = -mn * C;
#pragma unroll
    for (int r = 0; r < 16; ++r) p0[r] = fmaf(p0[r], C, mnC);
#pragma unroll
    for (int r = 0; r < 16; ++r) p1[r] = fmaf(p1[r], C, mnC);
#pragma unroll
    for (int r = 0; r < 16; ++r) p0[r] = __builtin_amdgcn_exp2f(p0[r]);
}
__device__ __forceinline__ void at_finishSM(f32x16& p0, f32x16& p1, float alpha, float& l_reg, bf16x8& pa0, bf16x8& pa1, bf16x8& pa2, bf16x8& pa3) {
#pragma unroll
    for (int r = 0; r < 16; ++r) p1[r] = __builtin_amdgcn_exp2f(p1[r]);
    float ps = 0;
#pragma unroll
    for (int r = 0; r < 16; ++r) ps += p0[r];
#pragma unroll
    for (int r = 0; r < 16; ++r) ps += p1[r];
    { auto rr = __builtin_amdgcn_permlane32_swap(__float_as_uint(ps), __float_as_uint(ps), false, false); ps = __uint_as_float(rr[0]) + __uint_as_float(rr[1]); }
    l_reg = l_reg * alpha + ps;
    PK4(p0, 0, pa0); PK4(p0, 8, pa1); PK4(p1, 0, pa2); PK4(p1, 8, pa3);
}
__device__ __forceinline__ void at_qkt(f32x16& p0, f32x16& p1, const LAS unsigned char* Kn, const LAS unsigned char* Kp, const bf16x8* qr, const int* kb, const int* pb) {
    p0 = f32x16{}; p1 = f32x16{};
#pragma unroll
    for (int d0 = 0; d0 < 8; ++d0) {
        const bf16x8 b0 = *(const LAS bf16x8*)(Kn + kb[d0 & 3] + 128 * (d0 >> 2)), b1 = *(const LAS bf16x8*)(Kn + kb[d0 & 3] + 128 * (d0 >> 2) + 8192);
        p0 = __builtin_amdgcn_mfma_f32_32x32x16_bf16(b0, qr[d0], p0, 0, 0, 0);
        p1 = __builtin_amdgcn_mfma_f32_32x32x16_bf16(b1, qr[d0], p1, 0, 0, 0); }
#pragma unroll
    for (int d0 = 0; d0 < 4; ++d0) {
        const bf16x8 b0 = *(const LAS bf16x8*)(Kp + pb[d0]), b1 = *(const LAS bf16x8*)(Kp + pb[d0] + 4096);
        p0 = __builtin_amdgcn_mfma_f32_32x32x16_bf16(b0, qr[8 + d0], p0, 0, 0, 0);
        p1 = __builtin_amdgcn_mfma_f32_32x32x16_bf16(b1, qr[8 + d0], p1, 0, 0, 0); }
}
template <int D0> __device__ __forceinline__ void at_pv_one(f32x16& od, unsigned vb, bf16x8 pa0, bf16x8 pa1, bf16x8 pa2, bf16x8 pa3) {
    const s16x4 l0 = tr_read<D0 * 512>(vb), h0 = tr_read<D0 * 512 + 2048>(vb), l1 = tr_read<D0 * 512 + 4096>(vb), h1 = tr_read<D0 * 512 + 4096 + 2048>(vb);
    const s16x4 l2 = tr_read<D0 * 512 + 8192>(vb), h2 = tr_read<D0 * 512 + 8192 + 2048>(vb), l3 = tr_read<D0 * 512 + 12288>(vb), h3 = tr_read<D0 * 512 + 12288 + 2048>(vb);
    asm volatile("s_waitcnt lgkmcnt(0)" ::: "memory"); SBAR();
    od = __builtin_amdgcn_mfma_f32_32x32x16_bf16(pa0, PKF(l0, h0), od, 0, 0, 0);
    od = __builtin_amdgcn_mfma_f32_32x32x16_bf16(pa1, PKF(l1, h1), od, 0, 0, 0);
    od = __builtin_amdgcn_mfma_f32_32x32x16_bf16(pa2, PKF(l2, h2), od, 0, 0, 0);
    od = __builtin_amdgcn_mfma_f32_32x32x16_bf16(pa3, PKF(l3, h3), od, 0, 0, 0);
}
__device__ __forceinline__ void at_pv(f32x16* o, unsigned vb, bf16x8 pa0, bf16x8 pa1, bf16x8 pa2, bf16x8 pa3) {
    at_pv_one<0>(o[0], vb, pa0, pa1, pa2, pa3); at_pv_one<1>(o[1], vb, pa0, pa1, pa2, pa3); at_pv_one<2>(o[2], vb, pa0, pa1, pa2, pa3); at_pv_one<3>(o[3], vb, pa0, pa1, pa2, pa3);
}
__device__ __forceinline__ void attn_unit(Frame& F, const bf16* Qrow0  , const bf16* KVh  , const bf16* KPEs  ,
                                          bf16* Orow0, int nkeys, const float* ROPE, int tpos0  ) {
    LAS unsigned char* lds = F.lds;
    const int tid = F.tid, wid = F.wave, lane = F.lane, r32 = lane & 31, hi = lane >> 5;
    LAS float* wsf = (LAS float*)(lds + AT_WS) + wid * 64; LAS float* li_l = wsf; LAS float* al_l = wsf + 32;
    float m_reg = -1e30f, l_reg = 0; f32x16 o[4] = {}; bf16x8 qr[12];
    { const bf16* Qw = Qrow0 + (size_t)(wid * 32 + r32) * 1536 + hi * 8;
#pragma unroll
      for (int d0 = 0; d0 < 12; ++d0) qr[d0] = *(const bf16x8*)(Qw + d0 * 16);
      if (tpos0 >= 0) {
          const int t = tpos0 + wid * 32 + r32;
#pragma unroll
          for (int half = 0; half < 2; ++half) {
              const float* cp = ROPE + (size_t)t * 32 + 16 * half + 8 * hi; const float* sp = cp + 65536;
              const v4u xa = __builtin_bit_cast(v4u, qr[8 + half]), xb = __builtin_bit_cast(v4u, qr[10 + half]);
              float x1[8], x2[8];
              x1[0] = bflo(xa.x); x1[1] = bfhi(xa.x); x1[2] = bflo(xa.y); x1[3] = bfhi(xa.y); x1[4] = bflo(xa.z); x1[5] = bfhi(xa.z); x1[6] = bflo(xa.w); x1[7] = bfhi(xa.w);
              x2[0] = bflo(xb.x); x2[1] = bfhi(xb.x); x2[2] = bflo(xb.y); x2[3] = bfhi(xb.y); x2[4] = bflo(xb.z); x2[5] = bfhi(xb.z); x2[6] = bflo(xb.w); x2[7] = bfhi(xb.w);
              float y1[8], y2[8];
#pragma unroll
              for (int j = 0; j < 8; ++j) { const float c = cp[j], s = sp[j]; y1[j] = x1[j] * c - x2[j] * s; y2[j] = x1[j] * s + x2[j] * c; }
              const v4u wa = {pk2(y1[0], y1[1]), pk2(y1[2], y1[3]), pk2(y1[4], y1[5]), pk2(y1[6], y1[7])}, wb = {pk2(y2[0], y2[1]), pk2(y2[2], y2[3]), pk2(y2[4], y2[5]), pk2(y2[6], y2[7])};
              if (half == 0) { qr[8] = __builtin_bit_cast(bf16x8, wa); qr[10] = __builtin_bit_cast(bf16x8, wb); } else { qr[9] = __builtin_bit_cast(bf16x8, wa); qr[11] = __builtin_bit_cast(bf16x8, wb); }
          }
      } }
    const unsigned vb0 = (unsigned)(uintptr_t)(lds + AT_V) + v_rd_base(lane);
#define AT_OPQ() int l_ = lane; asm volatile("" : "+v"(l_))
#define AT_KADDR() int kbs[4], pbs[4]; { AT_OPQ(); _Pragma("unroll") for (int b = 0; b < 4; ++b) { const int x = (32 * b + 16 * (l_ >> 5)) ^ ((l_ & 7) << 4); kbs[b] = (l_ & 31) * 256 + x; pbs[b] = (l_ & 31) * 128 + x; } }
#define AT_GLDS(gp, ldsoff) __builtin_amdgcn_global_load_lds((const unsigned*)(gp), (LAS unsigned*)(lds + (ldsoff)), 16, 0, 0)
#define AT_DMA_K(t, b) do { AT_OPQ(); const char* kb_ = (const char*)KVh + (size_t)(t) * (64 * 4096); const char* pb_ = (const char*)KPEs + (size_t)(t) * (64 * 128); \
    const int row0_ = 4 * wid + (l_ >> 4), cB0_ = ((l_ & 15) * 16) ^ ((row0_ & 7) << 4), row1_ = row0_ + 32, rowp_ = 8 * wid + (l_ >> 3), cBp_ = ((l_ & 7) * 16) ^ ((rowp_ & 7) << 4); \
    AT_GLDS(kb_ + (unsigned)(row0_ * 4096 + cB0_), AT_KN + (b) * AT_KNB + wid * 1024); AT_GLDS(kb_ + (unsigned)(row1_ * 4096 + cB0_), AT_KN + (b) * AT_KNB + (wid + 8) * 1024); \
    AT_GLDS(pb_ + (unsigned)(rowp_ * 128 + cBp_), AT_KP + (b) * AT_KPB + wid * 1024); } while (0)
#define AT_DMA_V(t, b) do { AT_OPQ(); const char* vb_ = (const char*)KVh + (size_t)(t) * (64 * 4096); \
    const int st_ = 2 * wid + (l_ >> 5), kk_ = (st_ >> 2) * 8 + ((l_ & 31) >> 2), key_ = (kk_ & ~0xC) | ((kk_ & 4) << 1) | ((kk_ & 8) >> 1), col_ = (st_ & 3) * 32 + (l_ & 3) * 8; \
    AT_GLDS(vb_ + (unsigned)(key_ * 4096 + (128 + col_) * 2), AT_V + (b) * AT_VB + wid * 1024); AT_GLDS(vb_ + (unsigned)((key_ + 32) * 4096 + (128 + col_) * 2), AT_V + (b) * AT_VB + (wid + 8) * 1024); } while (0)
#define AT_RESC(a) do { if (__any((a) < 1.f)) { if (hi == 0) al_l[r32] = (a); asm volatile("s_waitcnt lgkmcnt(0)" ::: "memory"); \
    _Pragma("unroll") for (int d = 0; d < 4; ++d) _Pragma("unroll") for (int r = 0; r < 16; ++r) o[d][r] *= al_l[crow(r, hi)]; } } while (0)
#define AT_SYNC() do { VM_WAIT(); __syncthreads(); } while (0)
    f32x16 pA0, pA1, pB0, pB1; float mnA, mnB, alA, alB; bf16x8 pa0, pa1, pa2, pa3; const int NT = nkeys / 64;
    const LAS unsigned char* Kn0 = lds + AT_KN; const LAS unsigned char* Kn1 = lds + AT_KN + AT_KNB; const LAS unsigned char* Kp0 = lds + AT_KP; const LAS unsigned char* Kp1 = lds + AT_KP + AT_KPB;
    AT_DMA_K(0, 0); AT_SYNC();
    AT_DMA_K(1, 1); AT_DMA_V(0, 0);
    { AT_KADDR(); at_qkt(pA0, pA1, Kn0, Kp0, qr, kbs, pbs); } at_partialSM(pA0, pA1, m_reg, mnA, alA);
    AT_SYNC();
    for (int j = 1; j + 1 < NT; j += 2) {
        AT_DMA_K(j + 1, 0); AT_DMA_V(j, 1);
        SBAR(); { AT_KADDR(); at_qkt(pB0, pB1, Kn1, Kp1, qr, kbs, pbs); }
        at_finishSM(pA0, pA1, alA, l_reg, pa0, pa1, pa2, pa3); SBAR();
        at_pv(o, vb0, pa0, pa1, pa2, pa3); at_partialSM(pB0, pB1, m_reg, mnB, alB);
        AT_RESC(alB); AT_SYNC();
        AT_DMA_K(j + 2, 1); AT_DMA_V(j + 1, 0);
        SBAR(); { AT_KADDR(); at_qkt(pA0, pA1, Kn0, Kp0, qr, kbs, pbs); }
        at_finishSM(pB0, pB1, alB, l_reg, pa0, pa1, pa2, pa3); SBAR();
        at_pv(o, vb0 + AT_VB, pa0, pa1, pa2, pa3); at_partialSM(pA0, pA1, m_reg, mnA, alA);
        AT_RESC(alA); AT_SYNC();
    }
    AT_DMA_V(NT - 1, 1);
    SBAR(); { AT_KADDR(); at_qkt(pB0, pB1, Kn1, Kp1, qr, kbs, pbs); }
    at_finishSM(pA0, pA1, alA, l_reg, pa0, pa1, pa2, pa3); SBAR();
    at_pv(o, vb0, pa0, pa1, pa2, pa3); at_partialSM(pB0, pB1, m_reg, mnB, alB);
    AT_RESC(alB); AT_SYNC();
    at_finishSM(pB0, pB1, alB, l_reg, pa0, pa1, pa2, pa3); SBAR();
    at_pv(o, vb0 + AT_VB, pa0, pa1, pa2, pa3);
    if (hi == 0) li_l[r32] = l_reg; asm volatile("s_waitcnt lgkmcnt(0)" ::: "memory");
    float rli[16];
#pragma unroll
    for (int r = 0; r < 16; ++r) rli[r] = __builtin_amdgcn_rcpf(li_l[crow(r, hi)]);
    bf16* Ow = Orow0 + (size_t)(wid * 32) * D;
#pragma unroll
    for (int r = 0; r < 16; r += 2) { const int orow = crow(r, hi);
#pragma unroll
        for (int d0 = 0; d0 < 4; ++d0) { const unsigned w = pk2(o[d0][r] * rli[r], o[d0][r + 1] * rli[r + 1]);
            Ow[(size_t)orow * D + d0 * 32 + r32] = (bf16)w; Ow[(size_t)(orow + 1) * D + d0 * 32 + r32] = (bf16)(w >> 16); } }
#undef AT_GLDS
#undef AT_OPQ
#undef AT_KADDR
#undef AT_DMA_K
#undef AT_DMA_V
#undef AT_RESC
#undef AT_SYNC
}
__device__ __forceinline__ void attn_phase(Frame& F, const Params& P, int li) {
    unsigned char* ws = PWS;
    const bf16* Q = (const bf16*)(ws + WS_Q); const bf16* KV = (const bf16*)(ws + WS_KV); const bf16* KPE = (const bf16*)(ws + WS_KPE) + (size_t)li * MKV * 64;
    bf16* OB = (bf16*)(ws + WS_HB); const float* ROPE = (const float*)(ws + WS_ROPE);
    for (int u = F.vcu; u < 256 + 128; u += F.G) {
        for (int k = 0; k < 2; ++k) {
            int qrow0, kvrow0, nkeys, h, tpos0;
            if (u < 256) { const int id = 2 * u + k, lb = id >> 6, qb = id & 7; h = (id >> 3) & 7; qrow0 = M_CTX + lb * L_LAT + qb * 256; kvrow0 = M_CTX + lb * LKV; nkeys = LKV; tpos0 = qb * 256; }
            else { if (k == 1) break; const int id = u - 256, b = id >> 3; h = id & 7; qrow0 = b * L_CTX; kvrow0 = b * L_CTX; nkeys = L_CTX; tpos0 = -1; }
            __syncthreads();
            attn_unit(F, Q + (size_t)qrow0 * 1536 + h * 192, KV + (size_t)kvrow0 * 2048 + h * 256, KPE + (size_t)kvrow0 * 64, OB + (size_t)qrow0 * D + h * 128, nkeys, ROPE, tpos0);
        }
    }
}

constexpr int N_PHASES = 2 + 2 * 18;
__global__ void __launch_bounds__(NWAVES * 64, 2) hyb_fwd(Params P) {
    extern __shared__ __attribute__((aligned(16))) unsigned char lds_raw[];
    Frame F;
    F.lds = (LAS unsigned char*)lds_raw;
    F.tid = threadIdx.x; F.lane = F.tid & 63; F.wave = __builtin_amdgcn_readfirstlane(F.tid >> 6);
    F.G = gridDim.x; { const int bx = blockIdx.x; F.vcu = (F.G % 8 == 0) ? (bx % 8) * (F.G / 8) + bx / 8 : bx; }
    volatile LAS unsigned* MISC = (volatile LAS unsigned*)(F.lds + LDS_MISC);
    if (F.tid < 64) MISC[F.tid] = 0u;
    if (F.tid < 30) { const unsigned long long v = F.tid < 28 ? (unsigned long long)P.in[F.tid] : (F.tid == 28 ? (unsigned long long)P.out : (unsigned long long)P.ws);
        volatile LAS unsigned* pt = (volatile LAS unsigned*)(F.lds + LDS_PT) + 2 * F.tid; pt[0] = (unsigned)v; pt[1] = (unsigned)(v >> 32); }
    __syncthreads();
    const int use_bar = P.use_bar, ph_hi = P.ph_hi;
    XcdBarrier bar; bar.bar = (unsigned*)(PWS + WS_CTL) + 4096; bar.x = 0; bar.st = nullptr;
    if (use_bar) bar = xcd_barrier_post((unsigned*)(PWS + WS_CTL) + 4096, MISC + 8);

    int dup_done = 0; (void)dup_done;
    for (int ph = P.ph_lo; ph < ph_hi; ++ph) {
#define REFRESH_ID() do { int t_ = threadIdx.x; asm volatile("" : "+v"(t_)); F.tid = t_; F.lane = t_ & 63; F.wave = __builtin_amdgcn_readfirstlane(t_ >> 6); \
          int g_ = gridDim.x, b_ = blockIdx.x; asm volatile("" : "+s"(g_), "+s"(b_)); F.G = g_; F.vcu = (g_ % 8 == 0) ? (b_ % 8) * (g_ / 8) + b_ / 8 : b_; F.bid = b_; } while (0)
        REFRESH_ID();
        unsigned char* ws = PWS;
        float* XO = POUT + OUT_Y;
        bf16* HB = (bf16*)(ws + WS_HB); bf16* YB = (bf16*)(ws + WS_Y); const float* SL = (const float*)(ws + WS_BIG);
        const float* MOD = (const float*)(ws + WS_MOD);
#if defined(HYB_DUP_MASK)
#define ROWX_FOR(kb) ((((HYB_DUP_MASK >> (kb)) & 1) && dup_done == 0) ? (float*)(ws + WS_BIG + 64 * MiB) : XO)
#else
#define ROWX_FOR(kb) XO
#endif
        if (ph == 0) { p0_prologue(F, P); }
        else if (ph == 1) {
            const float* m0 = MOD;
            row_pass(F, PIN(I_XP), PIN(I_XS), nullptr, nullptr, nullptr, nullptr, nullptr, PIN(I_NMIXPRE), m0 + 1024, m0, HB, false, true);
        } else {
            const int q = ph - 2, pair = q / 18, r = q % 18; const bool odd = r >= 9; const int l = 2 * pair + (odd ? 1 : 0), k = odd ? r - 9 : r;
            const float* ml = MOD + (size_t)l * 9 * 6144;
            const int kind = k < 3 ? (odd ? 10 + k : (k == 2 ? 8 : k)) : (k == 3 ? 2 : k == 4 ? 3 : k == 5 ? 4 : k == 6 ? 5 : k == 7 ? 7 : 6);
            if (kind == 0) {
                pg8::Gemm g{HB, (const bf16*)(ws + WS_WINE) + (size_t)pair * EVEN_NP * 1024, M, EVEN_NP, 1024}; pg8::StaticOrder S; S.init(M, EVEN_NP, F.G, F.bid, 1024);
                pg8::EpiBf16<0> E{(bf16*)(ws + WS_BIG), EVEN_NP};
                pg8::gemm_phase<pg8::EpiBf16<0>, pg8::StaticOrder, true, true>(F.lds, g, S, E, F.tid);
            } else if (kind == 1) {
                scan_phase(F, P, pair);
            } else if (kind == 8) {
                scan_combine(F, P, pair);
            } else if (kind == 2) {
                const bf16* W = odd ? (const bf16*)(ws + WS_WOUTO) + (size_t)pair * 1024 * 1024 : (const bf16*)(ws + WS_WOUTE) + (size_t)pair * 1024 * 1024;
                { pg8::Gemm g{HB, W, M, 1024, 1024}; pg8::TailSplitOrder S; S.init(F.bid, 1024, 1);
                  pg8::EpiYsplit E{YB, (float*)(ws + WS_BIG)};
                  pg8::gemm_phase<pg8::EpiYsplit, pg8::TailSplitOrder, true, true>(F.lds, g, S, E, F.tid); }
                REFRESH_ID();
                { pg8::Gemm g{HB, W, M, 1024, 1024}; pg8::TailSplitOrder S; S.init(F.bid, 1024, 2);
                  pg8::EpiYsplit E{YB, (float*)(PWS + WS_BIG)};
                  pg8::gemm_phase<pg8::EpiYsplit, pg8::TailSplitOrder, true, true>(F.lds, g, S, E, F.tid); }
            } else if (kind == 3) {
                const float* xa = l == 0 ? PIN(I_XP) : XO; const float* xb = l == 0 ? PIN(I_XS) : XO + (size_t)M_CTX * D;
                row_pass(F, xa, xb, ROWX_FOR(3), YB, SL, PIN(I_NMIXPOST) + l * 1024, ml + 2048, PIN(I_NMLPPRE) + l * 1024, ml + 4096, ml + 3072, HB, true, true);
            } else if (kind == 4) {
                pg8::Gemm g{HB, (const bf16*)(ws + WS_W1) + (size_t)l * 4096 * 1024, M, FF, 1024}; pg8::StaticOrder S; S.init(M, FF, F.G, F.bid, 1024);
                pg8::EpiBf16<1> E{(bf16*)(ws + WS_BIG), FF};
                pg8::gemm_phase<pg8::EpiBf16<1>, pg8::StaticOrder, true, true>(F.lds, g, S, E, F.tid);
            } else if (kind == 5) {
                pg8::Gemm g{(const bf16*)(ws + WS_BIG), (const bf16*)(ws + WS_W2) + (size_t)l * 1024 * 4096, M, 1024, FF}; pg8::TailSplitOrder S; S.init(F.bid, FF, 1);
                pg8::EpiYsplit E{YB, (float*)(ws + WS_BIG)};
                pg8::gemm_phase<pg8::EpiYsplit, pg8::TailSplitOrder, true, true>(F.lds, g, S, E, F.tid);
            } else if (kind == 7) {
                pg8::Gemm g{(const bf16*)(ws + WS_BIG), (const bf16*)(ws + WS_W2) + (size_t)l * 1024 * 4096, M, 1024, FF}; pg8::TailSplitOrder S; S.init(F.bid, FF, 2);
                pg8::EpiYsplit E{YB, (float*)(ws + WS_BIG)};
                pg8::gemm_phase<pg8::EpiYsplit, pg8::TailSplitOrder, true, true>(F.lds, g, S, E, F.tid);
            } else if (kind == 6) {
                const bool last = l == 3; const float* mn = ml + 9 * 6144; const int ln = last ? 3 : l + 1;
                row_pass(F, XO, XO + (size_t)M_CTX * D, ROWX_FOR(6), YB, SL, PIN(I_NMLPPOST) + l * 1024, ml + 5120, PIN(I_NMIXPRE) + ln * 1024, mn + 1024, mn, HB, true, !last);
            } else if (kind == 10) {
                pg8::Gemm g{HB, (const bf16*)(ws + WS_WINO) + (size_t)pair * ODD_NP * 1024, M, ODD_NP, 1024}; pg8::StaticOrder S; S.init(M, ODD_NP, F.G, F.bid, 1024);
                pg8::EpiOddIn E{(bf16*)(ws + WS_QN), (bf16*)(ws + WS_ACKV) + (size_t)pair * MKV * 256, (float*)(ws + WS_Y), POUT + OUT_CKV, POUT + OUT_KPE,
                                PIN(I_QAN) + pair * 256, PIN(I_KVAN) + pair * 256, pair};
                pg8::gemm_phase<pg8::EpiOddIn, pg8::StaticOrder, false, true>(F.lds, g, S, E, F.tid);
            } else if (kind == 11) {
                kpe_pass(F, P, pair); REFRESH_ID();
                { pg8::Gemm g{(const bf16*)(ws + WS_QN), (const bf16*)(ws + WS_WQB) + (size_t)pair * 1536 * 256, M, 1536, 256}; pg8::StaticOrder S; S.init(M, 1536, F.G, F.bid, 256);
                  pg8::EpiBf16<0> E{(bf16*)(ws + WS_Q), 1536};
                  pg8::gemm_phase<pg8::EpiBf16<0>, pg8::StaticOrder, true, true>(F.lds, g, S, E, F.tid); }
                REFRESH_ID();
                { pg8::Gemm g{(const bf16*)(ws + WS_ACKV) + (size_t)pair * MKV * 256, (const bf16*)(ws + WS_WKVB) + (size_t)pair * 2048 * 256, MKV, 2048, 256}; pg8::StaticOrder S; S.init(MKV, 2048, F.G, F.bid, 256);
                  pg8::EpiBf16<0> E{(bf16*)(ws + WS_KV), 2048};
                  pg8::gemm_phase<pg8::EpiBf16<0>, pg8::StaticOrder, true, true>(F.lds, g, S, E, F.tid); }
            } else if (kind == 12) {
                attn_phase(F, P, pair);
            }
        }
#if defined(HYB_DUP_MASK)
        { int kind_ = -1;
          if (ph == 0) kind_ = 13;
          else if (ph >= 2) { const int q_ = ph - 2, r_ = q_ % 18; const bool odd_ = r_ >= 9; const int k_ = odd_ ? r_ - 9 : r_;
              kind_ = k_ < 3 ? (odd_ ? 10 + k_ : (k_ == 2 ? 8 : k_)) : (k_ == 3 ? 2 : k_ == 4 ? 3 : k_ == 5 ? 4 : k_ == 6 ? 5 : k_ == 7 ? 7 : 6); }
          if (kind_ >= 0 && ((HYB_DUP_MASK >> kind_) & 1) && dup_done == 0) { dup_done = 1; if (use_bar) { bar.bar = (unsigned*)(PWS + WS_CTL) + 4096; xcd_barrier(bar); } else { VM_WAIT(); __syncthreads(); } --ph; continue; } }
        dup_done = 0;
        if (((HYB_DUP_MASK >> 14) & 1) && ph + 1 < ph_hi && use_bar) { bar.bar = (unsigned*)(PWS + WS_CTL) + 4096; xcd_barrier(bar); }
#endif
        if (ph + 1 < ph_hi) { if (use_bar) { bar.bar = (unsigned*)(PWS + WS_CTL) + 4096; xcd_barrier(bar); } else { VM_WAIT(); __syncthreads(); } }
    }
}

#ifndef HYB_N_LAUNCHES
#define HYB_N_LAUNCHES 1
#endif
extern "C" void kernel_launch(void* const* d_in, const int* in_sizes, int n_in, void* d_out, int out_size, void* d_ws, size_t ws_size, hipStream_t stream) {
    static int grid = 0;
    if (grid == 0) {
        if (n_in != 28 || out_size != 27787264 || ws_size < WS_END) { fprintf(stderr, "kernel_launch: unexpected shapes: n_in %d out %d ws %zu (need >= %zu)\n", n_in, out_size, ws_size, (size_t)WS_END); grid = -1; return; }
        int dev = 0, cus = 0, per_cu = 0;
        if (hipGetDevice(&dev) != hipSuccess || hipDeviceGetAttribute(&cus, hipDeviceAttributeMultiprocessorCount, dev) != hipSuccess) { grid = -1; return; }
        if (hipFuncSetAttribute((const void*)hyb_fwd, hipFuncAttributeMaxDynamicSharedMemorySize, LDS_BYTES) != hipSuccess) { fprintf(stderr, "kernel_launch: hipFuncSetAttribute failed\n"); grid = -1; return; }
        if (hipOccupancyMaxActiveBlocksPerMultiprocessor(&per_cu, (const void*)hyb_fwd, NWAVES * 64, LDS_BYTES) != hipSuccess || per_cu < 1) { fprintf(stderr, "kernel_launch: occupancy query reports %d\n", per_cu); }
        (void)hipGetLastError();
        grid = cus;
    }
    if (grid < 0) return;
    (void)hipMemsetAsync((char*)d_ws + WS_CTL, 0, CTL_ZERO_BYTES, stream);
    Params a{};
    for (int i = 0; i < 28; ++i) a.in[i] = (const float*)d_in[i];
    a.out = (float*)d_out; a.ws = (unsigned char*)d_ws;
#if HYB_N_LAUNCHES == 1
    a.ph_lo = 0; a.ph_hi = N_PHASES; a.use_bar = 1; a.pad = 0;
    hipLaunchKernelGGL(hyb_fwd, dim3(grid), dim3(NWAVES * 64), LDS_BYTES, stream, a);
#else
    for (int ph = 0; ph < N_PHASES; ++ph) { a.ph_lo = ph; a.ph_hi = ph + 1; a.use_bar = 0; a.pad = 0;
        hipLaunchKernelGGL(hyb_fwd, dim3(grid), dim3(NWAVES * 64), LDS_BYTES, stream, a); }
#endif
    const hipError_t le = hipPeekAtLastError();
    if (le != hipSuccess) fprintf(stderr, "kernel_launch: launch failed: %s\n", hipGetErrorName(le));
}
```

Baseline: 3.494 ms.

## Use bf16 split-K slabs and residual, triple-buffer attention, merge W2 phases

Several changes land together. The split-K partial slabs and the residual stream are stored in bf16 instead of fp32, which halves that memory traffic. The attention K/V pipeline moves from double to triple LDS buffering with partial vmcnt waits instead of full drains. The two W2 split-K phases are merged into one phase, removing a grid barrier. The cache conversion moves into the odd-layer phase, sharing one ACKV/KPE buffer across layers, and the final row pass prefetches X before its barrier. The cost is reduced accumulation precision for the residual and the partial sums.

```diff
diff --git a/kernel.hip b/kernel.hip
--- a/kernel.hip
+++ b/kernel.hip
@@ -68,7 +68,7 @@
 };
 struct EpiYsplit {
     static constexpr bool PERM = true, AFTER_DRAIN = false;
-    bf16_t* Y; float* SL;
+    bf16_t* Y; bf16_t* SL;
     __device__ __forceinline__ void operator()(const f32x4 (&acc)[2][2][4][2], const Unit& u, int wr, int wc, int fr, int fq) const {
         const int row0 = u.pm * BM + wr * 64 + fr; const int col0 = u.pn * BM + wc * 32 + 8 * fq;
         if (u.ks < 0) {
@@ -81,13 +81,15 @@
                         u32x4 w; w.x = cvt_pk_bf16(v0[0], v0[1]); w.y = cvt_pk_bf16(v0[2], v0[3]); w.z = cvt_pk_bf16(v1[0], v1[1]); w.w = cvt_pk_bf16(v1[2], v1[3]);
                         *(u32x4*)(rowp + bj * HALF) = w; } }
         } else {
-            float* base = SL + (size_t)u.ks * (4096 * 1024);
+            bf16_t* base = SL + (size_t)u.ks * (4096 * 1024);
 #pragma unroll
             for (int ai = 0; ai < 2; ++ai)
 #pragma unroll
-                for (int m = 0; m < 4; ++m) { float* rowp = base + (size_t)(row0 - 16384 + ai * HALF + m * 16) * 1024 + col0;
-#pragma unroll
-                    for (int bj = 0; bj < 2; ++bj) { *(f32x4*)(rowp + bj * HALF) = acc[ai][bj][m][0]; *(f32x4*)(rowp + bj * HALF + 4) = acc[ai][bj][m][1]; } }
+                for (int m = 0; m < 4; ++m) { bf16_t* rowp = base + (size_t)(row0 - 16384 + ai * HALF + m * 16) * 1024 + col0;
+#pragma unroll
+                    for (int bj = 0; bj < 2; ++bj) { const f32x4 v0 = acc[ai][bj][m][0], v1 = acc[ai][bj][m][1];
+                        u32x4 w; w.x = cvt_pk_bf16(v0[0], v0[1]); w.y = cvt_pk_bf16(v0[2], v0[3]); w.z = cvt_pk_bf16(v1[0], v1[1]); w.w = cvt_pk_bf16(v1[2], v1[3]);
+                        *(u32x4*)(rowp + bj * HALF) = w; } }
         }
     }
 };
@@ -274,22 +276,22 @@
 constexpr size_t WS_CTL = 0, CTL_ZERO_BYTES = 64 * 1024;
 constexpr size_t WS_MOD = 1 * MiB;
 constexpr size_t WS_ROPE = 2 * MiB;
-constexpr size_t WS_SS = 3 * MiB;
-constexpr size_t WS_KPE = 5 * MiB;
-constexpr size_t WS_ACKV = 11 * MiB;
-constexpr size_t WS_WINE = 35 * MiB;
-constexpr size_t WS_WOUTE = 48 * MiB;
-constexpr size_t WS_WINO = 52 * MiB;
-constexpr size_t WS_WQB = 55 * MiB;
-constexpr size_t WS_WKVB = 57 * MiB;
-constexpr size_t WS_WOUTO = 59 * MiB;
-constexpr size_t WS_W1 = 63 * MiB;
-constexpr size_t WS_W2 = 95 * MiB;
-constexpr size_t WS_HB = 127 * MiB;
-constexpr size_t WS_Y = 167 * MiB;
-constexpr size_t WS_BIG = 207 * MiB;
+constexpr size_t WS_KPE = 3 * MiB;
+constexpr size_t WS_ACKV = 6 * MiB;
+constexpr size_t WS_WINE = 18 * MiB;
+constexpr size_t WS_WOUTE = 31 * MiB;
+constexpr size_t WS_WINO = 35 * MiB;
+constexpr size_t WS_WQB = 38 * MiB;
+constexpr size_t WS_WKVB = 40 * MiB;
+constexpr size_t WS_WOUTO = 42 * MiB;
+constexpr size_t WS_W1 = 46 * MiB;
+constexpr size_t WS_W2 = 78 * MiB;
+constexpr size_t WS_HB = 110 * MiB;
+constexpr size_t WS_Y = 150 * MiB;
+constexpr size_t WS_BIG = 190 * MiB;
 constexpr size_t WS_Q = WS_BIG, WS_KV = WS_BIG + 60 * MiB, WS_QN = WS_BIG + 148 * MiB;
-constexpr size_t WS_END = 367 * MiB;
+constexpr size_t WS_SLAB = 350 * MiB;
+constexpr size_t WS_END = 382 * MiB;
 
 constexpr int RING_BYTES = 131072;
 constexpr int LDS_MISC = 155648;
@@ -469,46 +471,50 @@
     const int gt = F.vcu * 512 + F.tid, NGT = F.G * 512;
     for (int i = gt; i < 2 * 224 * 128; i += NGT) { const int l = i / (224 * 128), q = i % (224 * 128); *(GAS v4u*)((bf16*)(ws + WS_WINE) + ((size_t)l * EVEN_NP + EVEN_N) * 1024 + (size_t)q * 8) = (v4u){0u, 0u, 0u, 0u}; }
     for (int i = gt; i < 2 * 192 * 128; i += NGT) { const int l = i / (192 * 128), q = i % (192 * 128); *(GAS v4u*)((bf16*)(ws + WS_WINO) + ((size_t)l * ODD_NP + ODD_N) * 1024 + (size_t)q * 8) = (v4u){0u, 0u, 0u, 0u}; }
-    const float* cckv_ = PIN(I_CCKV); const float* ckpe_ = PIN(I_CKPE);
-    for (int i = gt; i < 8 * 2 * 256 * 32; i += NGT) { const int c8 = i & 31, t = (i >> 5) & 255, li = (i >> 13) & 1, b = i >> 14;
-        const float* s = cckv_ + (size_t)i * 8; const f32x4 a = *(const f32x4*)s, c = *(const f32x4*)(s + 4);
-        *(GAS v4u*)((bf16*)(ws + WS_ACKV) + ((size_t)li * MKV + 4096 + b * LKV + t) * 256 + c8 * 8) = (v4u){pk2(a[0], a[1]), pk2(a[2], a[3]), pk2(c[0], c[1]), pk2(c[2], c[3])}; }
-    for (int i = gt; i < 8 * 2 * 256 * 8; i += NGT) { const int c8 = i & 7, t = (i >> 3) & 255, li = (i >> 11) & 1, b = i >> 12;
-        const float* s = ckpe_ + (size_t)i * 8; const f32x4 a = *(const f32x4*)s, c = *(const f32x4*)(s + 4);
-        *(GAS v4u*)((bf16*)(ws + WS_KPE) + ((size_t)li * MKV + 4096 + b * LKV + t) * 64 + c8 * 8) = (v4u){pk2(a[0], a[1]), pk2(a[2], a[3]), pk2(c[0], c[1]), pk2(c[2], c[3])}; }
     for (int i = gt; i < 2048 * 32; i += NGT) { const int t = i >> 5, j = i & 31; const float inv = powf(10000.0f, -(float)(j & 15) / 16.0f);
         const float ang = (float)(j < 16 ? (t >> 6) : (t & 63)) * inv;
         ((float*)(ws + WS_ROPE))[i] = cosf(ang); ((float*)(ws + WS_ROPE))[65536 + i] = sinf(ang); }
 }
 
-__device__ __forceinline__ void row_pass(Frame& F, const float* xa, const float* xb, float* xout, const bf16* Y, const float* SL, const float* g_post, const float* gate,
+__device__ __forceinline__ void row_y(f32x4 (&yv)[4], const bf16* Y, const bf16* SL, int row, int l4) {
+    if (row < 16384) {
+#pragma unroll
+        for (int j = 0; j < 4; ++j) { const v2u yw = *(const v2u*)(Y + (size_t)row * D + l4 + 256 * j); yv[j] = (f32x4){bflo(yw.x), bfhi(yw.x), bflo(yw.y), bfhi(yw.y)}; }
+    } else {
+        const bf16* sp = SL + (size_t)(row - 16384) * D + l4;
+#pragma unroll
+        for (int j = 0; j < 4; ++j) { const v2u w0 = *(const v2u*)(sp + 256 * j), w1 = *(const v2u*)(sp + 4194304 + 256 * j), w2 = *(const v2u*)(sp + 2 * 4194304 + 256 * j), w3 = *(const v2u*)(sp + 3 * 4194304 + 256 * j);
+            yv[j] = ((f32x4){bflo(w0.x), bfhi(w0.x), bflo(w0.y), bfhi(w0.y)} + (f32x4){bflo(w1.x), bfhi(w1.x), bflo(w1.y), bfhi(w1.y)}) +
+                    ((f32x4){bflo(w2.x), bfhi(w2.x), bflo(w2.y), bfhi(w2.y)} + (f32x4){bflo(w3.x), bfhi(w3.x), bflo(w3.y), bfhi(w3.y)}); }
+    }
+}
+__device__ __forceinline__ void row_post(f32x4 (&v)[4], const f32x4 (&yv)[4], const float* g_post, const float* gate, int n, int l4) {
+    float s = 0.f;
+#pragma unroll
+    for (int j = 0; j < 4; ++j) s += (yv[j][0] * yv[j][0] + yv[j][1] * yv[j][1]) + (yv[j][2] * yv[j][2] + yv[j][3] * yv[j][3]);
+    const float rstd = __builtin_amdgcn_rsqf(wave_sum(s) * (1.0f / 1024.0f) + EPS);
+#pragma unroll
+    for (int j = 0; j < 4; ++j) { const int c = l4 + 256 * j;
+        const f32x4 gp = *(const f32x4*)(g_post + c), gt = *(const f32x4*)(gate + (size_t)n * 6144 + c);
+        v[j] = v[j] + gt * ((yv[j] * rstd) * gp); }
+}
+__device__ __forceinline__ void row_pass(Frame& F, const float* xa, const float* xb, bool xin_f32, bf16* XB, const bf16* Y, const bf16* SL, const float* g_post, const float* gate,
                                          const float* g_pre, const float* scale, const float* shift, bf16* H, bool has_post, bool has_pre) {
     const int gw = F.vcu * NWAVES + F.wave, NGW = F.G * NWAVES, l4 = F.lane * 4;
     for (int row = gw; row < M; row += NGW) {
         const int n = row < M_CTX ? 8 : ((row - M_CTX) >> 11);
-        const float* xr = row < M_CTX ? xa + (size_t)row * D : xb + (size_t)(row - M_CTX) * D;
         f32x4 v[4];
-#pragma unroll
-        for (int j = 0; j < 4; ++j) v[j] = *(const f32x4*)(xr + l4 + 256 * j);
+        if (xin_f32) { const float* xr = row < M_CTX ? xa + (size_t)row * D : xb + (size_t)(row - M_CTX) * D;
+#pragma unroll
+            for (int j = 0; j < 4; ++j) v[j] = *(const f32x4*)(xr + l4 + 256 * j);
+        } else {
+#pragma unroll
+            for (int j = 0; j < 4; ++j) { const v2u xw = *(const v2u*)(XB + (size_t)row * D + l4 + 256 * j); v[j] = (f32x4){bflo(xw.x), bfhi(xw.x), bflo(xw.y), bfhi(xw.y)}; }
+        }
         if (has_post) {
-            f32x4 yv[4];
-            if (row < 16384) {
-#pragma unroll
-                for (int j = 0; j < 4; ++j) { const v2u yw = *(const v2u*)(Y + (size_t)row * D + l4 + 256 * j); yv[j] = (f32x4){bflo(yw.x), bfhi(yw.x), bflo(yw.y), bfhi(yw.y)}; }
-            } else {
-                const float* sp = SL + (size_t)(row - 16384) * D + l4;
-#pragma unroll
-                for (int j = 0; j < 4; ++j) yv[j] = (*(const f32x4*)(sp + 256 * j) + *(const f32x4*)(sp + 4194304 + 256 * j)) + (*(const f32x4*)(sp + 2 * 4194304 + 256 * j) + *(const f32x4*)(sp + 3 * 4194304 + 256 * j));
-            }
-            float s = 0.f;
-#pragma unroll
-            for (int j = 0; j < 4; ++j) s += (yv[j][0] * yv[j][0] + yv[j][1] * yv[j][1]) + (yv[j][2] * yv[j][2] + yv[j][3] * yv[j][3]);
-            const float rstd = __builtin_amdgcn_rsqf(wave_sum(s) * (1.0f / 1024.0f) + EPS);
-#pragma unroll
-            for (int j = 0; j < 4; ++j) { const int c = l4 + 256 * j;
-                const f32x4 gp = *(const f32x4*)(g_post + c), gt = *(const f32x4*)(gate + (size_t)n * 6144 + c);
-                v[j] = v[j] + gt * ((yv[j] * rstd) * gp);
-                *(f32x4*)(xout + (size_t)row * D + c) = v[j]; }
+            f32x4 yv[4]; row_y(yv, Y, SL, row, l4); row_post(v, yv, g_post, gate, n, l4);
+#pragma unroll
+            for (int j = 0; j < 4; ++j) *(v2u*)(XB + (size_t)row * D + l4 + 256 * j) = (v2u){pk2(v[j][0], v[j][1]), pk2(v[j][2], v[j][3])};
         }
         if (has_pre) {
             float s = 0.f;
@@ -517,11 +523,33 @@
             const float rstd = __builtin_amdgcn_rsqf(wave_sum(s) * (1.0f / 1024.0f) + EPS);
 #pragma unroll
             for (int j = 0; j < 4; ++j) { const int c = l4 + 256 * j;
-                const f32x4 gp = *(const f32x4*)(g_pre + c), sc = *(const f32x4*)(scale + (size_t)n * 6144 + c), sh = *(const f32x4*)(shift + (size_t)n * 6144 + c);
+                const f32x4 gp = *(const f32x4*)(g_post == nullptr ? g_pre + c : g_pre + c), sc = *(const f32x4*)(scale + (size_t)n * 6144 + c), sh = *(const f32x4*)(shift + (size_t)n * 6144 + c);
                 const f32x4 h = ((v[j] * rstd) * gp) * (1.0f + sc) + sh;
                 *(v2u*)(H + (size_t)row * D + c) = (v2u){pk2(h[0], h[1]), pk2(h[2], h[3])}; }
         }
     }
+}
+__device__ __forceinline__ void row_pass_final(Frame& F, const XcdBarrier& bar, const bf16* XB, float* OUT, const bf16* Y, const bf16* SL, const float* g_post, const float* gate) {
+    const int gw = F.vcu * NWAVES + F.wave, NGW = F.G * NWAVES, l4 = F.lane * 4;
+    v2u xw[10][4];
+#pragma unroll
+    for (int i = 0; i < 10; ++i) { const int row = gw + i * NGW;
+        if (row < M) {
+#pragma unroll
+            for (int j = 0; j < 4; ++j) xw[i][j] = *(const v2u*)(XB + (size_t)row * D + l4 + 256 * j);
+        } }
+    xcd_barrier(bar);
+#pragma unroll
+    for (int i = 0; i < 10; ++i) { const int row = gw + i * NGW;
+        if (row < M) {
+            const int n = row < M_CTX ? 8 : ((row - M_CTX) >> 11);
+            f32x4 v[4], yv[4];
+#pragma unroll
+            for (int j = 0; j < 4; ++j) v[j] = (f32x4){bflo(xw[i][j].x), bfhi(xw[i][j].x), bflo(xw[i][j].y), bfhi(xw[i][j].y)};
+            row_y(yv, Y, SL, row, l4); row_post(v, yv, g_post, gate, n, l4);
+#pragma unroll
+            for (int j = 0; j < 4; ++j) *(f32x4*)(OUT + (size_t)row * D + l4 + 256 * j) = v[j];
+        } }
 }
 
 __device__ __forceinline__ int crow(int r, int hi) { return (r & 3) + 8 * (r >> 2) + 4 * hi; }
@@ -730,10 +758,21 @@
     }
 }
 
+__device__ __forceinline__ void cache_pass(Frame& F, const Params& P, int li) {
+    unsigned char* ws = PWS;
+    const int gt = F.vcu * 512 + F.tid, NGT = F.G * 512;
+    const float* cckv_ = PIN(I_CCKV); const float* ckpe_ = PIN(I_CKPE);
+    for (int i = gt; i < 8 * 256 * 32; i += NGT) { const int c8 = i & 31, t = (i >> 5) & 255, b = i >> 13;
+        const float* s = cckv_ + ((size_t)((b * 2 + li) * 256 + t) * 32 + c8) * 8; const f32x4 a = *(const f32x4*)s, c = *(const f32x4*)(s + 4);
+        *(GAS v4u*)((bf16*)(ws + WS_ACKV) + ((size_t)4096 + b * LKV + t) * 256 + c8 * 8) = (v4u){pk2(a[0], a[1]), pk2(a[2], a[3]), pk2(c[0], c[1]), pk2(c[2], c[3])}; }
+    for (int i = gt; i < 8 * 256 * 8; i += NGT) { const int c8 = i & 7, t = (i >> 3) & 255, b = i >> 11;
+        const float* s = ckpe_ + ((size_t)((b * 2 + li) * 256 + t) * 8 + c8) * 8; const f32x4 a = *(const f32x4*)s, c = *(const f32x4*)(s + 4);
+        *(GAS v4u*)((bf16*)(ws + WS_KPE) + ((size_t)4096 + b * LKV + t) * 64 + c8 * 8) = (v4u){pk2(a[0], a[1]), pk2(a[2], a[3]), pk2(c[0], c[1]), pk2(c[2], c[3])}; }
+}
 __device__ __forceinline__ void kpe_pass(Frame& F, const Params& P, int li) {
     unsigned char* ws = PWS;
     const float* KR = (const float*)(ws + WS_Y); const float* ROPE = (const float*)(ws + WS_ROPE);
-    bf16* KPE = (bf16*)(ws + WS_KPE) + (size_t)li * MKV * 64;
+    bf16* KPE = (bf16*)(ws + WS_KPE);
     const int gt = F.vcu * 512 + F.tid, NGT = F.G * 512;
     for (int i = gt; i < M * 4; i += NGT) {
         const int row = i >> 2, c8 = i & 3;
@@ -753,7 +792,7 @@
 
 constexpr float ATT_SCALE = 0.07216878364870322f;
 constexpr float ATT_THR = 8.f;
-constexpr int AT_V = 0, AT_KN = 32768, AT_KP = 65536, AT_WS = 81920, AT_VB = 16384, AT_KNB = 16384, AT_KPB = 8192;
+constexpr int AT_V = 0, AT_KN = 49152, AT_KP = 98304, AT_WS = 122880, AT_VB = 16384, AT_KNB = 16384, AT_KPB = 8192;
 #define KSWZ(row, colB) ((row) * 256 + ((colB) ^ (((row) & 7) << 4)))
 #define KPSWZ(row, colB) ((row) * 128 + ((colB) ^ (((row) & 7) << 4)))
 __device__ __forceinline__ void at_partialSM(f32x16& p0, f32x16& p1, float& m_reg, float& mn, float& alpha) {
@@ -849,32 +888,31 @@
     AT_GLDS(vb_ + (unsigned)(key_ * 4096 + (128 + col_) * 2), AT_V + (b) * AT_VB + wid * 1024); AT_GLDS(vb_ + (unsigned)((key_ + 32) * 4096 + (128 + col_) * 2), AT_V + (b) * AT_VB + (wid + 8) * 1024); } while (0)
 #define AT_RESC(a) do { if (__any((a) < 1.f)) { if (hi == 0) al_l[r32] = (a); asm volatile("s_waitcnt lgkmcnt(0)" ::: "memory"); \
     _Pragma("unroll") for (int d = 0; d < 4; ++d) _Pragma("unroll") for (int r = 0; r < 16; ++r) o[d][r] *= al_l[crow(r, hi)]; } } while (0)
-#define AT_SYNC() do { VM_WAIT(); __syncthreads(); } while (0)
+#define AT_WAITBAR(N) do { asm volatile("s_waitcnt vmcnt(" #N ") lgkmcnt(0)" ::: "memory"); __builtin_amdgcn_s_barrier(); asm volatile("" ::: "memory"); } while (0)
     f32x16 pA0, pA1, pB0, pB1; float mnA, mnB, alA, alB; bf16x8 pa0, pa1, pa2, pa3; const int NT = nkeys / 64;
-    const LAS unsigned char* Kn0 = lds + AT_KN; const LAS unsigned char* Kn1 = lds + AT_KN + AT_KNB; const LAS unsigned char* Kp0 = lds + AT_KP; const LAS unsigned char* Kp1 = lds + AT_KP + AT_KPB;
-    AT_DMA_K(0, 0); AT_SYNC();
-    AT_DMA_K(1, 1); AT_DMA_V(0, 0);
-    { AT_KADDR(); at_qkt(pA0, pA1, Kn0, Kp0, qr, kbs, pbs); } at_partialSM(pA0, pA1, m_reg, mnA, alA);
-    AT_SYNC();
-    for (int j = 1; j + 1 < NT; j += 2) {
-        AT_DMA_K(j + 1, 0); AT_DMA_V(j, 1);
-        SBAR(); { AT_KADDR(); at_qkt(pB0, pB1, Kn1, Kp1, qr, kbs, pbs); }
-        at_finishSM(pA0, pA1, alA, l_reg, pa0, pa1, pa2, pa3); SBAR();
-        at_pv(o, vb0, pa0, pa1, pa2, pa3); at_partialSM(pB0, pB1, m_reg, mnB, alB);
-        AT_RESC(alB); AT_SYNC();
-        AT_DMA_K(j + 2, 1); AT_DMA_V(j + 1, 0);
-        SBAR(); { AT_KADDR(); at_qkt(pA0, pA1, Kn0, Kp0, qr, kbs, pbs); }
-        at_finishSM(pB0, pB1, alB, l_reg, pa0, pa1, pa2, pa3); SBAR();
-        at_pv(o, vb0 + AT_VB, pa0, pa1, pa2, pa3); at_partialSM(pA0, pA1, m_reg, mnA, alA);
-        AT_RESC(alA); AT_SYNC();
-    }
-    AT_DMA_V(NT - 1, 1);
-    SBAR(); { AT_KADDR(); at_qkt(pB0, pB1, Kn1, Kp1, qr, kbs, pbs); }
-    at_finishSM(pA0, pA1, alA, l_reg, pa0, pa1, pa2, pa3); SBAR();
-    at_pv(o, vb0, pa0, pa1, pa2, pa3); at_partialSM(pB0, pB1, m_reg, mnB, alB);
-    AT_RESC(alB); AT_SYNC();
+    AT_DMA_K(0, 0); AT_DMA_K(1, 1); AT_DMA_V(0, 0); AT_WAITBAR(0);
+    int s = 0;
+#define AT_S1 (s == 2 ? 0 : s + 1)
+#define AT_S2 (s == 0 ? 2 : s - 1)
+#define AT_STEP(CUR0, CUR1, MNC, ALC, PRV0, PRV1, ALP, t, MODE) do { \
+        if (MODE == 2) { AT_DMA_K((t) + 2, AT_S2); } if (MODE >= 1) { AT_DMA_V((t) + 1, AT_S1); } \
+        SBAR(); { AT_KADDR(); at_qkt(CUR0, CUR1, lds + AT_KN + s * AT_KNB, lds + AT_KP + s * AT_KPB, qr, kbs, pbs); } \
+        at_finishSM(PRV0, PRV1, ALP, l_reg, pa0, pa1, pa2, pa3); SBAR(); \
+        at_pv(o, vb0 + AT_S2 * AT_VB, pa0, pa1, pa2, pa3); at_partialSM(CUR0, CUR1, m_reg, MNC, ALC); \
+        AT_RESC(ALC); if (MODE == 2) AT_WAITBAR(5); else if (MODE == 1) AT_WAITBAR(2); else AT_WAITBAR(0); s = AT_S1; } while (0)
+    AT_DMA_K(2, 2); AT_DMA_V(1, 1);
+    { AT_KADDR(); at_qkt(pA0, pA1, lds + AT_KN, lds + AT_KP, qr, kbs, pbs); } at_partialSM(pA0, pA1, m_reg, mnA, alA);
+    AT_WAITBAR(5); s = 1;
+    int t = 1;
+    for (; t + 4 < NT; t += 2) {
+        AT_STEP(pB0, pB1, mnB, alB, pA0, pA1, alA, t, 2);
+        AT_STEP(pA0, pA1, mnA, alA, pB0, pB1, alB, t + 1, 2);
+    }
+    AT_STEP(pB0, pB1, mnB, alB, pA0, pA1, alA, NT - 3, 2);
+    AT_STEP(pA0, pA1, mnA, alA, pB0, pB1, alB, NT - 2, 1);
+    AT_STEP(pB0, pB1, mnB, alB, pA0, pA1, alA, NT - 1, 0);
     at_finishSM(pB0, pB1, alB, l_reg, pa0, pa1, pa2, pa3); SBAR();
-    at_pv(o, vb0 + AT_VB, pa0, pa1, pa2, pa3);
+    at_pv(o, vb0 + AT_S2 * AT_VB, pa0, pa1, pa2, pa3);
     if (hi == 0) li_l[r32] = l_reg; asm volatile("s_waitcnt lgkmcnt(0)" ::: "memory");
     float rli[16];
 #pragma unroll
@@ -891,11 +929,14 @@
 #undef AT_DMA_K
 #undef AT_DMA_V
 #undef AT_RESC
-#undef AT_SYNC
+#undef AT_WAITBAR
+#undef AT_S1
+#undef AT_S2
+#undef AT_STEP
 }
 __device__ __forceinline__ void attn_phase(Frame& F, const Params& P, int li) {
     unsigned char* ws = PWS;
-    const bf16* Q = (const bf16*)(ws + WS_Q); const bf16* KV = (const bf16*)(ws + WS_KV); const bf16* KPE = (const bf16*)(ws + WS_KPE) + (size_t)li * MKV * 64;
+    const bf16* Q = (const bf16*)(ws + WS_Q); const bf16* KV = (const bf16*)(ws + WS_KV); const bf16* KPE = (const bf16*)(ws + WS_KPE);
     bf16* OB = (bf16*)(ws + WS_HB); const float* ROPE = (const float*)(ws + WS_ROPE);
     for (int u = F.vcu; u < 256 + 128; u += F.G) {
         for (int k = 0; k < 2; ++k) {
@@ -908,7 +949,7 @@
     }
 }
 
-constexpr int N_PHASES = 2 + 2 * 18;
+constexpr int N_PHASES = 2 + 2 * 16;
 __global__ void __launch_bounds__(NWAVES * 64, 2) hyb_fwd(Params P) {
     extern __shared__ __attribute__((aligned(16))) unsigned char lds_raw[];
     Frame F;
@@ -930,22 +971,17 @@
           int g_ = gridDim.x, b_ = blockIdx.x; asm volatile("" : "+s"(g_), "+s"(b_)); F.G = g_; F.vcu = (g_ % 8 == 0) ? (b_ % 8) * (g_ / 8) + b_ / 8 : b_; F.bid = b_; } while (0)
         REFRESH_ID();
         unsigned char* ws = PWS;
-        float* XO = POUT + OUT_Y;
-        bf16* HB = (bf16*)(ws + WS_HB); bf16* YB = (bf16*)(ws + WS_Y); const float* SL = (const float*)(ws + WS_BIG);
+        bf16* XBF = (bf16*)(POUT + OUT_Y);
+        bf16* HB = (bf16*)(ws + WS_HB); bf16* YB = (bf16*)(ws + WS_Y); const bf16* SL = (const bf16*)(ws + WS_SLAB);
         const float* MOD = (const float*)(ws + WS_MOD);
-#if defined(HYB_DUP_MASK)
-#define ROWX_FOR(kb) ((((HYB_DUP_MASK >> (kb)) & 1) && dup_done == 0) ? (float*)(ws + WS_BIG + 64 * MiB) : XO)
-#else
-#define ROWX_FOR(kb) XO
-#endif
         if (ph == 0) { p0_prologue(F, P); }
         else if (ph == 1) {
             const float* m0 = MOD;
-            row_pass(F, PIN(I_XP), PIN(I_XS), nullptr, nullptr, nullptr, nullptr, nullptr, PIN(I_NMIXPRE), m0 + 1024, m0, HB, false, true);
+            row_pass(F, PIN(I_XP), PIN(I_XS), true, nullptr, nullptr, nullptr, nullptr, nullptr, PIN(I_NMIXPRE), m0 + 1024, m0, HB, false, true);
         } else {
-            const int q = ph - 2, pair = q / 18, r = q % 18; const bool odd = r >= 9; const int l = 2 * pair + (odd ? 1 : 0), k = odd ? r - 9 : r;
+            const int q = ph - 2, pair = q / 16, r = q % 16; const bool odd = r >= 8; const int l = 2 * pair + (odd ? 1 : 0), k = odd ? r - 8 : r;
             const float* ml = MOD + (size_t)l * 9 * 6144;
-            const int kind = k < 3 ? (odd ? 10 + k : (k == 2 ? 8 : k)) : (k == 3 ? 2 : k == 4 ? 3 : k == 5 ? 4 : k == 6 ? 5 : k == 7 ? 7 : 6);
+            const int kind = k < 3 ? (odd ? 10 + k : (k == 2 ? 8 : k)) : (k == 3 ? 2 : k == 4 ? 3 : k == 5 ? 4 : k == 6 ? 5 : 6);
             if (kind == 0) {
                 pg8::Gemm g{HB, (const bf16*)(ws + WS_WINE) + (size_t)pair * EVEN_NP * 1024, M, EVEN_NP, 1024}; pg8::StaticOrder S; S.init(M, EVEN_NP, F.G, F.bid, 1024);
                 pg8::EpiBf16<0> E{(bf16*)(ws + WS_BIG), EVEN_NP};
@@ -957,42 +993,43 @@
             } else if (kind == 2) {
                 const bf16* W = odd ? (const bf16*)(ws + WS_WOUTO) + (size_t)pair * 1024 * 1024 : (const bf16*)(ws + WS_WOUTE) + (size_t)pair * 1024 * 1024;
                 { pg8::Gemm g{HB, W, M, 1024, 1024}; pg8::TailSplitOrder S; S.init(F.bid, 1024, 1);
-                  pg8::EpiYsplit E{YB, (float*)(ws + WS_BIG)};
+                  pg8::EpiYsplit E{YB, (bf16*)(ws + WS_SLAB)};
                   pg8::gemm_phase<pg8::EpiYsplit, pg8::TailSplitOrder, true, true>(F.lds, g, S, E, F.tid); }
                 REFRESH_ID();
                 { pg8::Gemm g{HB, W, M, 1024, 1024}; pg8::TailSplitOrder S; S.init(F.bid, 1024, 2);
-                  pg8::EpiYsplit E{YB, (float*)(PWS + WS_BIG)};
+                  pg8::EpiYsplit E{YB, (bf16*)(PWS + WS_SLAB)};
                   pg8::gemm_phase<pg8::EpiYsplit, pg8::TailSplitOrder, true, true>(F.lds, g, S, E, F.tid); }
             } else if (kind == 3) {
-                const float* xa = l == 0 ? PIN(I_XP) : XO; const float* xb = l == 0 ? PIN(I_XS) : XO + (size_t)M_CTX * D;
-                row_pass(F, xa, xb, ROWX_FOR(3), YB, SL, PIN(I_NMIXPOST) + l * 1024, ml + 2048, PIN(I_NMLPPRE) + l * 1024, ml + 4096, ml + 3072, HB, true, true);
+                row_pass(F, PIN(I_XP), PIN(I_XS), l == 0, XBF, YB, SL, PIN(I_NMIXPOST) + l * 1024, ml + 2048, PIN(I_NMLPPRE) + l * 1024, ml + 4096, ml + 3072, HB, true, true);
             } else if (kind == 4) {
                 pg8::Gemm g{HB, (const bf16*)(ws + WS_W1) + (size_t)l * 4096 * 1024, M, FF, 1024}; pg8::StaticOrder S; S.init(M, FF, F.G, F.bid, 1024);
                 pg8::EpiBf16<1> E{(bf16*)(ws + WS_BIG), FF};
                 pg8::gemm_phase<pg8::EpiBf16<1>, pg8::StaticOrder, true, true>(F.lds, g, S, E, F.tid);
             } else if (kind == 5) {
-                pg8::Gemm g{(const bf16*)(ws + WS_BIG), (const bf16*)(ws + WS_W2) + (size_t)l * 1024 * 4096, M, 1024, FF}; pg8::TailSplitOrder S; S.init(F.bid, FF, 1);
-                pg8::EpiYsplit E{YB, (float*)(ws + WS_BIG)};
-                pg8::gemm_phase<pg8::EpiYsplit, pg8::TailSplitOrder, true, true>(F.lds, g, S, E, F.tid);
-            } else if (kind == 7) {
-                pg8::Gemm g{(const bf16*)(ws + WS_BIG), (const bf16*)(ws + WS_W2) + (size_t)l * 1024 * 4096, M, 1024, FF}; pg8::TailSplitOrder S; S.init(F.bid, FF, 2);
-                pg8::EpiYsplit E{YB, (float*)(ws + WS_BIG)};
-                pg8::gemm_phase<pg8::EpiYsplit, pg8::TailSplitOrder, true, true>(F.lds, g, S, E, F.tid);
+                { pg8::Gemm g{(const bf16*)(ws + WS_BIG), (const bf16*)(ws + WS_W2) + (size_t)l * 1024 * 4096, M, 1024, FF}; pg8::TailSplitOrder S; S.init(F.bid, FF, 1);
+                  pg8::EpiYsplit E{YB, (bf16*)(ws + WS_SLAB)};
+                  pg8::gemm_phase<pg8::EpiYsplit, pg8::TailSplitOrder, true, true>(F.lds, g, S, E, F.tid); }
+                REFRESH_ID();
+                { pg8::Gemm g{(const bf16*)(PWS + WS_BIG), (const bf16*)(PWS + WS_W2) + (size_t)l * 1024 * 4096, M, 1024, FF}; pg8::TailSplitOrder S; S.init(F.bid, FF, 2);
+                  pg8::EpiYsplit E{(bf16*)(PWS + WS_Y), (bf16*)(PWS + WS_SLAB)};
+                  pg8::gemm_phase<pg8::EpiYsplit, pg8::TailSplitOrder, true, true>(F.lds, g, S, E, F.tid); }
             } else if (kind == 6) {
-                const bool last = l == 3; const float* mn = ml + 9 * 6144; const int ln = last ? 3 : l + 1;
-                row_pass(F, XO, XO + (size_t)M_CTX * D, ROWX_FOR(6), YB, SL, PIN(I_NMLPPOST) + l * 1024, ml + 5120, PIN(I_NMIXPRE) + ln * 1024, mn + 1024, mn, HB, true, !last);
+                const float* mn = ml + 9 * 6144;
+                if (l < 3) row_pass(F, nullptr, nullptr, false, XBF, YB, SL, PIN(I_NMLPPOST) + l * 1024, ml + 5120, PIN(I_NMIXPRE) + (l + 1) * 1024, mn + 1024, mn, HB, true, true);
+                else { bar.bar = (unsigned*)(PWS + WS_CTL) + 4096; row_pass_final(F, bar, XBF, POUT + OUT_Y, YB, SL, PIN(I_NMLPPOST) + l * 1024, ml + 5120); }
             } else if (kind == 10) {
                 pg8::Gemm g{HB, (const bf16*)(ws + WS_WINO) + (size_t)pair * ODD_NP * 1024, M, ODD_NP, 1024}; pg8::StaticOrder S; S.init(M, ODD_NP, F.G, F.bid, 1024);
-                pg8::EpiOddIn E{(bf16*)(ws + WS_QN), (bf16*)(ws + WS_ACKV) + (size_t)pair * MKV * 256, (float*)(ws + WS_Y), POUT + OUT_CKV, POUT + OUT_KPE,
+                pg8::EpiOddIn E{(bf16*)(ws + WS_QN), (bf16*)(ws + WS_ACKV), (float*)(ws + WS_Y), POUT + OUT_CKV, POUT + OUT_KPE,
                                 PIN(I_QAN) + pair * 256, PIN(I_KVAN) + pair * 256, pair};
                 pg8::gemm_phase<pg8::EpiOddIn, pg8::StaticOrder, false, true>(F.lds, g, S, E, F.tid);
+                REFRESH_ID(); cache_pass(F, P, pair);
             } else if (kind == 11) {
                 kpe_pass(F, P, pair); REFRESH_ID();
                 { pg8::Gemm g{(const bf16*)(ws + WS_QN), (const bf16*)(ws + WS_WQB) + (size_t)pair * 1536 * 256, M, 1536, 256}; pg8::StaticOrder S; S.init(M, 1536, F.G, F.bid, 256);
                   pg8::EpiBf16<0> E{(bf16*)(ws + WS_Q), 1536};
                   pg8::gemm_phase<pg8::EpiBf16<0>, pg8::StaticOrder, true, true>(F.lds, g, S, E, F.tid); }
                 REFRESH_ID();
-                { pg8::Gemm g{(const bf16*)(ws + WS_ACKV) + (size_t)pair * MKV * 256, (const bf16*)(ws + WS_WKVB) + (size_t)pair * 2048 * 256, MKV, 2048, 256}; pg8::StaticOrder S; S.init(MKV, 2048, F.G, F.bid, 256);
+                { pg8::Gemm g{(const bf16*)(ws + WS_ACKV), (const bf16*)(ws + WS_WKVB) + (size_t)pair * 2048 * 256, MKV, 2048, 256}; pg8::StaticOrder S; S.init(MKV, 2048, F.G, F.bid, 256);
                   pg8::EpiBf16<0> E{(bf16*)(ws + WS_KV), 2048};
                   pg8::gemm_phase<pg8::EpiBf16<0>, pg8::StaticOrder, true, true>(F.lds, g, S, E, F.tid); }
             } else if (kind == 12) {
@@ -1002,8 +1039,8 @@
 #if defined(HYB_DUP_MASK)
         { int kind_ = -1;
           if (ph == 0) kind_ = 13;
-          else if (ph >= 2) { const int q_ = ph - 2, r_ = q_ % 18; const bool odd_ = r_ >= 9; const int k_ = odd_ ? r_ - 9 : r_;
-              kind_ = k_ < 3 ? (odd_ ? 10 + k_ : (k_ == 2 ? 8 : k_)) : (k_ == 3 ? 2 : k_ == 4 ? 3 : k_ == 5 ? 4 : k_ == 6 ? 5 : k_ == 7 ? 7 : 6); }
+          else if (ph >= 2) { const int q_ = ph - 2, r_ = q_ % 16; const bool odd_ = r_ >= 8; const int k_ = odd_ ? r_ - 8 : r_;
+              kind_ = k_ < 3 ? (odd_ ? 10 + k_ : (k_ == 2 ? 8 : k_)) : (k_ == 3 ? 2 : k_ == 4 ? 3 : k_ == 5 ? 4 : k_ == 6 ? 5 : 6); }
           if (kind_ >= 0 && ((HYB_DUP_MASK >> kind_) & 1) && dup_done == 0) { dup_done = 1; if (use_bar) { bar.bar = (unsigned*)(PWS + WS_CTL) + 4096; xcd_barrier(bar); } else { VM_WAIT(); __syncthreads(); } --ph; continue; } }
         dup_done = 0;
         if (((HYB_DUP_MASK >> 14) & 1) && ph + 1 < ph_hi && use_bar) { bar.bar = (unsigned*)(PWS + WS_CTL) + 4096; xcd_barrier(bar); }
@@ -1012,9 +1049,6 @@
     }
 }
 
-#ifndef HYB_N_LAUNCHES
-#define HYB_N_LAUNCHES 1
-#endif
 extern "C" void kernel_launch(void* const* d_in, const int* in_sizes, int n_in, void* d_out, int out_size, void* d_ws, size_t ws_size, hipStream_t stream) {
     static int grid = 0;
     if (grid == 0) {
@@ -1031,13 +1065,8 @@
     Params a{};
     for (int i = 0; i < 28; ++i) a.in[i] = (const float*)d_in[i];
     a.out = (float*)d_out; a.ws = (unsigned char*)d_ws;
-#if HYB_N_LAUNCHES == 1
     a.ph_lo = 0; a.ph_hi = N_PHASES; a.use_bar = 1; a.pad = 0;
     hipLaunchKernelGGL(hyb_fwd, dim3(grid), dim3(NWAVES * 64), LDS_BYTES, stream, a);
-#else
-    for (int ph = 0; ph < N_PHASES; ++ph) { a.ph_lo = ph; a.ph_hi = ph + 1; a.use_bar = 0; a.pad = 0;
-        hipLaunchKernelGGL(hyb_fwd, dim3(grid), dim3(NWAVES * 64), LDS_BYTES, stream, a); }
-#endif
     const hipError_t le = hipPeekAtLastError();
     if (le != hipSuccess) fprintf(stderr, "kernel_launch: launch failed: %s\n", hipGetErrorName(le));
 }
```

Result: faster. 3.394 ms (-2.9%).
